# Kernel optimization log

Measured on AMD Instinct MI355X. Metric: run time of the kernel, lower is better.

Reference implementation:

```python
"""Hybrid autoregressive decoder trunk: one inference step serving a prompt group and a sample group with the same weights.

Layer i uses token mixer (i mod 3): 0 = Mamba-2 SSD, 1 = GLA, 2 = dilated sliding-window attention. Every layer is
  x = x + mixer(rmsnorm(x)); x = x + swiglu(rmsnorm(x)); final rmsnorm at the end. DEPTH = 4 -> A, B, C, A.

Inputs
  x_prompt        (BATCH, SEQ, D_MODEL)            new sequences, positions 0..SEQ-1
  x_sample        (DEC_BATCH, DEC_SEQ, D_MODEL)    new tokens at positions PAST_LEN..PAST_LEN+DEC_SEQ-1
  state_ssm       (N_SSM_LAYERS, DEC_BATCH, SSM_N_HEADS, SSM_HEAD_DIM, SSM_D_STATE)  SSD recurrent state
  state_ssm_conv  (N_SSM_LAYERS, DEC_BATCH, SSM_CONV-1, SSM_CONV_DIM)  last pre-conv x/B/C rows
  state_gla       (N_GLA_LAYERS, DEC_BATCH, GLA_N_HEADS, GLA_HEAD_K, GLA_HEAD_V)  GLA matrix state
  cache_kv_g{0,1,2} (N_ATT_LAYERS, DEC_BATCH, min(W_g, PAST_LEN), 2, ATT_HEADS_PER_GROUP, ATT_HEAD_DIM)
                  contiguous window buffers (k, v after rotary) of the last min(W_g, PAST_LEN) positions, W = 128/512/2048
  then the weights (stacked over the layers of each kind).

Output tuple
  (y_prompt (BATCH, SEQ, D), y_sample (DEC_BATCH, DEC_SEQ, D),
   ssm_prompt (N_SSM, BATCH, H, P, N), ssm_sample (N_SSM, DEC_BATCH, H, P, N),
   conv_prompt (N_SSM, BATCH, 3, CONV_DIM), conv_sample (N_SSM, DEC_BATCH, 3, CONV_DIM),
   gla_prompt (N_GLA, BATCH, 4, 128, 256), gla_sample (N_GLA, DEC_BATCH, 4, 128, 256),
   kv_g0_prompt (N_ATT, BATCH, min(128, SEQ), 2, 4, 64), kv_g0_sample (N_ATT, DEC_BATCH, min(128, PAST_LEN+DEC_SEQ), 2, 4, 64),
   kv_g1_prompt, kv_g1_sample (window 512), kv_g2_prompt, kv_g2_sample (window 2048))
"""
import jax
import jax.numpy as jnp
from jax import lax

D_MODEL = 1024
BATCH = 2
SEQ = 8192
DEPTH = 4
DEC_BATCH = 32
DEC_SEQ = 4
PAST_LEN = 8192

N_MIXERS = 3
NORM_EPS = 1e-6
D_FF = -(-(8 * D_MODEL) // (3 * 256)) * 256

SSM_D_INNER = 2 * D_MODEL
SSM_HEAD_DIM = 64
SSM_N_HEADS = SSM_D_INNER // SSM_HEAD_DIM
SSM_N_GROUPS = 4
SSM_D_STATE = 128
SSM_CONV = 4
SSM_CHUNK = 128
SSM_CONV_DIM = SSM_D_INNER + 2 * SSM_N_GROUPS * SSM_D_STATE
SSM_IN_DIM = SSM_D_INNER + SSM_CONV_DIM + SSM_N_HEADS

GLA_N_HEADS = 4
GLA_DK = D_MODEL // 2
GLA_DV = D_MODEL
GLA_HEAD_K = GLA_DK // GLA_N_HEADS
GLA_HEAD_V = GLA_DV // GLA_N_HEADS
GLA_GATE_RANK = 16
GLA_GATE_NORM = 16.0
GLA_CHUNK = 32
GLA_IN_DIM = 2 * GLA_DK + 2 * GLA_DV + GLA_GATE_RANK

ATT_GROUPS = ((128, 1), (512, 4), (2048, 16))
ATT_HEADS_PER_GROUP = 4
ATT_HEAD_DIM = 64
ATT_N_HEADS = ATT_HEADS_PER_GROUP * len(ATT_GROUPS)
ATT_ROT_DIM = ATT_HEAD_DIM // 4
ROPE_THETA = 500000.0
ATT_BLOCK = 128

N_SSM_LAYERS = len(range(0, DEPTH, N_MIXERS))
N_GLA_LAYERS = len(range(1, DEPTH, N_MIXERS))
N_ATT_LAYERS = len(range(2, DEPTH, N_MIXERS))


def rmsnorm(x, g):
    xf = x.astype(jnp.float32)
    inv = lax.rsqrt(jnp.mean(xf * xf, axis=-1, keepdims=True) + NORM_EPS)
    return (xf * inv).astype(x.dtype) * g


def swiglu(x, w_gate, w_up, w_down):
    return (jax.nn.silu(x @ w_gate) * (x @ w_up)) @ w_down


def causal_dwconv(x, buf, w, b):
    xp = jnp.concatenate([buf, x], axis=1)
    L = x.shape[1]
    y = b
    for t in range(SSM_CONV):
        y = y + xp[:, t:t + L] * w[t]
    return y, xp[:, -(SSM_CONV - 1):]


def segsum(a):
    T = a.shape[-1]
    cs = jnp.cumsum(a, axis=-1)
    diff = cs[..., :, None] - cs[..., None, :]
    lower = jnp.arange(T)[:, None] >= jnp.arange(T)[None, :]
    return jnp.where(lower, diff, -jnp.inf)


def ssd_scan(x, dt, A, Bm, Cm, h0, chunk):
    b, l, H, P = x.shape
    G, N = Bm.shape[-2:]
    hg = H // G
    c = l // chunk
    xdt = (x * dt[..., None].astype(x.dtype)).reshape(b, c, chunk, G, hg, P)
    a = (A * dt).reshape(b, c, chunk, G, hg).transpose(0, 3, 4, 1, 2)
    Bc = Bm.reshape(b, c, chunk, G, N)
    Cc = Cm.reshape(b, c, chunk, G, N)
    a_cs = jnp.cumsum(a, axis=-1)
    Ldec = jnp.exp(segsum(a)).astype(x.dtype)
    CB = jnp.einsum('bcqgn,bcsgn->bgcqs', Cc, Bc)
    y_diag = jnp.einsum('bgcqs,bghcqs,bcsghp->bcqghp', CB, Ldec, xdt)
    decay_st = jnp.exp(a_cs[..., -1:] - a_cs).astype(x.dtype)
    st = jnp.einsum('bcqgn,bghcq,bcqghp->bcghpn', Bc, decay_st, xdt)
    st = jnp.concatenate([h0.reshape(b, 1, G, hg, P, N).astype(st.dtype), st], axis=1)
    a_last = jnp.pad(a_cs[..., -1], ((0, 0), (0, 0), (0, 0), (1, 0)))
    dchunk = jnp.exp(segsum(a_last)).astype(x.dtype)
    new_st = jnp.einsum('bghzc,bcghpn->bzghpn', dchunk, st)
    st_in, h_final = new_st[:, :-1], new_st[:, -1]
    y_off = jnp.einsum('bcqgn,bcghpn,bghcq->bcqghp', Cc, st_in, jnp.exp(a_cs).astype(x.dtype))
    y = (y_diag + y_off).reshape(b, l, H, P)
    return y, h_final.reshape(b, H, P, N)


def mamba2_mixer(h, conv_buf, ssm_state, w_in, conv_w, conv_b, dt_bias, a_log, d_skip, norm_w, w_out, chunk):
    b, l, _ = h.shape
    z, xbc, dt = jnp.split(h @ w_in, [SSM_D_INNER, SSM_D_INNER + SSM_CONV_DIM], axis=-1)
    xbc, conv_new = causal_dwconv(xbc, conv_buf, conv_w, conv_b)
    xbc = jax.nn.silu(xbc)
    xs, Bm, Cm = jnp.split(xbc, [SSM_D_INNER, SSM_D_INNER + SSM_N_GROUPS * SSM_D_STATE], axis=-1)
    xs = xs.reshape(b, l, SSM_N_HEADS, SSM_HEAD_DIM)
    Bm = Bm.reshape(b, l, SSM_N_GROUPS, SSM_D_STATE)
    Cm = Cm.reshape(b, l, SSM_N_GROUPS, SSM_D_STATE)
    dt = jax.nn.softplus((dt + dt_bias).astype(jnp.float32))
    A = -jnp.exp(a_log.astype(jnp.float32))
    y, ssm_new = ssd_scan(xs, dt, A, Bm, Cm, ssm_state, chunk)
    y = (y + xs * d_skip[:, None]).reshape(b, l, SSM_D_INNER) * jax.nn.silu(z)
    y = rmsnorm(y.reshape(b, l, SSM_N_GROUPS, -1), norm_w.reshape(SSM_N_GROUPS, -1)).reshape(b, l, SSM_D_INNER)
    return y @ w_out, conv_new, ssm_new.astype(ssm_state.dtype)


def gla_chunk_scan(q, k, v, log_a, s0, chunk):
    b, l, H, _ = q.shape
    c = l // chunk
    causal = jnp.arange(chunk)[:, None] >= jnp.arange(chunk)[None, :]

    def to_chunks(t):
        return t.reshape(b, c, chunk, H, t.shape[-1]).swapaxes(0, 1)

    def step(S, inp):
        qc, kc, vc, gc = inp
        bcum = jnp.cumsum(gc, axis=1)
        q_t = qc * jnp.exp(bcum).astype(qc.dtype)
        k_t = kc * jnp.exp(-bcum).astype(kc.dtype)
        att = jnp.where(causal, jnp.einsum('bqhk,bshk->bhqs', q_t, k_t), 0.0)
        o = jnp.einsum('bhqs,bshv->bqhv', att, vc) + jnp.einsum('bqhk,bhkv->bqhv', q_t, S)
        b_last = bcum[:, -1]
        k_dec = kc * jnp.exp(b_last[:, None] - bcum).astype(kc.dtype)
        S_new = S * jnp.exp(b_last)[..., None].astype(S.dtype) + jnp.einsum('bqhk,bqhv->bhkv', k_dec, vc)
        return S_new.astype(S.dtype), o

    S, o = lax.scan(step, s0, (to_chunks(q), to_chunks(k), to_chunks(v), to_chunks(log_a)))
    return o.swapaxes(0, 1).reshape(b, l, H, v.shape[-1]), S


def gla_mixer(h, s0, w_in, w_gate, gate_bias, norm_w, w_out, chunk):
    b, l, _ = h.shape
    q, k, v, r, g_low = jnp.split(h @ w_in, [GLA_DK, 2 * GLA_DK, 2 * GLA_DK + GLA_DV, 2 * GLA_DK + 2 * GLA_DV], axis=-1)
    log_a = jax.nn.log_sigmoid((g_low @ w_gate + gate_bias).astype(jnp.float32)) / GLA_GATE_NORM
    hk = lambda t: t.reshape(b, l, GLA_N_HEADS, GLA_HEAD_K)
    o, s_new = gla_chunk_scan(hk(q) * GLA_HEAD_K ** -0.5, hk(k), v.reshape(b, l, GLA_N_HEADS, GLA_HEAD_V),
                              hk(log_a), s0, chunk)
    o = rmsnorm(o, norm_w).reshape(b, l, GLA_DV) * jax.nn.silu(r)
    return o @ w_out, s_new


def rope_partial(x, pos):
    inv_freq = ROPE_THETA ** (-jnp.arange(0, ATT_ROT_DIM, 2, dtype=jnp.float32) / ATT_ROT_DIM)
    ang = pos.astype(jnp.float32)[:, None] * inv_freq
    cos, sin = jnp.cos(ang)[:, None, :], jnp.sin(ang)[:, None, :]
    half = ATT_ROT_DIM // 2
    x1, x2, rest = x[..., :half], x[..., half:ATT_ROT_DIM], x[..., ATT_ROT_DIM:]
    rot = jnp.concatenate([x1 * cos - x2 * sin, x2 * cos + x1 * sin], axis=-1).astype(x.dtype)
    return jnp.concatenate([rot, rest], axis=-1)


def masked_softmax_stats(s, valid):
    s = jnp.where(valid, s, -jnp.inf)
    mx = jnp.max(s, axis=-1, keepdims=True)
    p = jnp.exp(s - mx)
    den = jnp.sum(p, axis=-1, keepdims=True)
    return p / den, (mx + jnp.log(den))[..., 0]


def dilated_window_prompt(q, kv, window, dilation):
    b, l, hg, dh = q.shape
    m = l // dilation
    span = window // dilation
    N = b * dilation

    def by_residue(t):
        t = t.reshape((b, m, dilation) + t.shape[2:])
        return jnp.moveaxis(t, 2, 1).reshape((N, m) + t.shape[3:])

    def pad_seq(t, front, back):
        return jnp.pad(t, [(0, 0), (front, back)] + [(0, 0)] * (t.ndim - 2))

    qs, kvs = by_residue(q), by_residue(kv)
    nb = -(-m // ATT_BLOCK)
    mp = nb * ATT_BLOCK
    qb = pad_seq(qs, 0, mp - m).reshape(N, nb, ATT_BLOCK, hg, dh)
    kvp = pad_seq(kvs, ATT_BLOCK, mp - m).reshape(N, nb + 1, ATT_BLOCK, 2, hg, dh)
    kvb = jnp.concatenate([kvp[:, :-1], kvp[:, 1:]], axis=2)
    s = jnp.einsum('nbqhd,nbkhd->nbhqk', qb, kvb[:, :, :, 0]).astype(jnp.float32) * ATT_HEAD_DIM ** -0.5
    qi = jnp.arange(ATT_BLOCK)[:, None]
    kj = jnp.arange(2 * ATT_BLOCK)[None, :]
    dist = ATT_BLOCK + qi - kj
    key_pos = jnp.arange(nb)[:, None, None] * ATT_BLOCK - ATT_BLOCK + kj[None]
    valid = (dist >= 0)[None] & (dist <= span)[None] & (key_pos >= 0)
    p, lse = masked_softmax_stats(s, valid[None, :, None])
    o = jnp.einsum('nbhqk,nbkhd->nbqhd', p.astype(q.dtype), kvb[:, :, :, 1])
    o = o.reshape(N, mp, hg, dh)[:, :m].reshape(b, dilation, m, hg, dh)
    o = jnp.moveaxis(o, 1, 2).reshape(b, l, hg, dh)
    lse = lse.transpose(0, 1, 3, 2).reshape(N, mp, hg)[:, :m].reshape(b, dilation, m, hg)
    lse = jnp.moveaxis(lse, 1, 2).reshape(b, l, hg)
    return o, lse


def dilated_window_sample(q, kv_new, kv_buf, window, dilation):
    L = kv_buf.shape[1]
    s_len = q.shape[1]
    kvx = jnp.concatenate([kv_buf, kv_new], axis=1)
    span = window // dilation
    idx = L + jnp.arange(s_len)[:, None] - dilation * jnp.arange(span + 1)[None, :]
    valid = idx >= 0
    g = kvx[:, jnp.maximum(idx, 0)]
    sc = jnp.einsum('bshd,bsjhd->bshj', q, g[:, :, :, 0]).astype(jnp.float32) * ATT_HEAD_DIM ** -0.5
    p, lse = masked_softmax_stats(sc, valid[None, :, None, :])
    o = jnp.einsum('bshj,bsjhd->bshd', p.astype(q.dtype), g[:, :, :, 1])
    keep = min(window, L + s_len)
    return o, lse, kvx[:, -keep:]


def dilated_attn_mixer(h, pos, kv_bufs, w_qkv, w_out):
    b, l, _ = h.shape
    qkv = (h @ w_qkv).reshape(b, l, 3, ATT_N_HEADS, ATT_HEAD_DIM)
    q = rope_partial(qkv[:, :, 0], pos)
    k = rope_partial(qkv[:, :, 1], pos)
    v = qkv[:, :, 2]
    outs, lses, new_kv = [], [], []
    for gi, (window, dilation) in enumerate(ATT_GROUPS):
        hs = slice(gi * ATT_HEADS_PER_GROUP, (gi + 1) * ATT_HEADS_PER_GROUP)
        kv = jnp.stack([k[:, :, hs], v[:, :, hs]], axis=2)
        if kv_bufs is None:
            o, lse = dilated_window_prompt(q[:, :, hs], kv, window, dilation)
            new_kv.append(kv[:, -min(window, l):])
        else:
            o, lse, kv_upd = dilated_window_sample(q[:, :, hs], kv, kv_bufs[gi], window, dilation)
            new_kv.append(kv_upd)
        outs.append(o)
        lses.append(lse)
    alpha = jax.nn.softmax(jnp.stack(lses, axis=0), axis=0)
    mixed = jnp.concatenate([o * alpha[gi][..., None].astype(o.dtype) for gi, o in enumerate(outs)], axis=2)
    return mixed.reshape(b, l, ATT_N_HEADS * ATT_HEAD_DIM) @ w_out, new_kv


def setup_inputs(seed: int = 0) -> dict:
    key = jax.random.key(seed)
    k = jax.random.split(key, 32)
    nrm = lambda kk, shape, scale: jax.random.normal(kk, shape, jnp.float32) * scale
    u = jax.random.uniform(k[16], (N_SSM_LAYERS, SSM_N_HEADS), jnp.float32)
    dt0 = jnp.exp(u * (jnp.log(0.1) - jnp.log(0.001)) + jnp.log(0.001))
    kv_shape = lambda w: (N_ATT_LAYERS, DEC_BATCH, min(w, PAST_LEN), 2, ATT_HEADS_PER_GROUP, ATT_HEAD_DIM)
    return {
        'x_prompt': nrm(k[0], (BATCH, SEQ, D_MODEL), 1.0),
        'x_sample': nrm(k[1], (DEC_BATCH, DEC_SEQ, D_MODEL), 1.0),
        'state_ssm': nrm(k[2], (N_SSM_LAYERS, DEC_BATCH, SSM_N_HEADS, SSM_HEAD_DIM, SSM_D_STATE), 0.1),
        'state_ssm_conv': nrm(k[3], (N_SSM_LAYERS, DEC_BATCH, SSM_CONV - 1, SSM_CONV_DIM), 1.0),
        'state_gla': nrm(k[4], (N_GLA_LAYERS, DEC_BATCH, GLA_N_HEADS, GLA_HEAD_K, GLA_HEAD_V), 0.1),
        'cache_kv_g0': nrm(k[5], kv_shape(ATT_GROUPS[0][0]), 1.0),
        'cache_kv_g1': nrm(k[6], kv_shape(ATT_GROUPS[1][0]), 1.0),
        'cache_kv_g2': nrm(k[7], kv_shape(ATT_GROUPS[2][0]), 1.0),
        'norm_mix': 1.0 + nrm(k[8], (DEPTH, D_MODEL), 0.02),
        'norm_ffn': 1.0 + nrm(k[9], (DEPTH, D_MODEL), 0.02),
        'ffn_gate': nrm(k[10], (DEPTH, D_MODEL, D_FF), D_MODEL ** -0.5),
        'ffn_up': nrm(k[11], (DEPTH, D_MODEL, D_FF), D_MODEL ** -0.5),
        'ffn_down': nrm(k[12], (DEPTH, D_FF, D_MODEL), D_FF ** -0.5),
        'ssm_w_in': nrm(k[13], (N_SSM_LAYERS, D_MODEL, SSM_IN_DIM), D_MODEL ** -0.5),
        'ssm_conv_w': nrm(k[14], (N_SSM_LAYERS, SSM_CONV, SSM_CONV_DIM), SSM_CONV ** -0.5),
        'ssm_conv_b': nrm(k[15], (N_SSM_LAYERS, SSM_CONV_DIM), 0.01),
        'ssm_dt_bias': dt0 + jnp.log(-jnp.expm1(-dt0)),
        'ssm_a_log': jnp.log(jax.random.uniform(k[17], (N_SSM_LAYERS, SSM_N_HEADS), jnp.float32, 1.0, 16.0)),
        'ssm_d': 1.0 + nrm(k[18], (N_SSM_LAYERS, SSM_N_HEADS), 0.1),
        'ssm_norm': 1.0 + nrm(k[19], (N_SSM_LAYERS, SSM_D_INNER), 0.02),
        'ssm_w_out': nrm(k[20], (N_SSM_LAYERS, SSM_D_INNER, D_MODEL), SSM_D_INNER ** -0.5),
        'gla_w_in': nrm(k[21], (N_GLA_LAYERS, D_MODEL, GLA_IN_DIM), D_MODEL ** -0.5),
        'gla_w_gate': nrm(k[22], (N_GLA_LAYERS, GLA_GATE_RANK, GLA_DK), GLA_GATE_RANK ** -0.5),
        'gla_gate_bias': nrm(k[23], (N_GLA_LAYERS, GLA_DK), 0.1),
        'gla_norm': 1.0 + nrm(k[24], (N_GLA_LAYERS, GLA_HEAD_V), 0.02),
        'gla_w_out': nrm(k[25], (N_GLA_LAYERS, GLA_DV, D_MODEL), GLA_DV ** -0.5),
        'att_w_qkv': nrm(k[26], (N_ATT_LAYERS, D_MODEL, 3 * ATT_N_HEADS * ATT_HEAD_DIM), D_MODEL ** -0.5),
        'att_w_out': nrm(k[27], (N_ATT_LAYERS, ATT_N_HEADS * ATT_HEAD_DIM, D_MODEL), (ATT_N_HEADS * ATT_HEAD_DIM) ** -0.5),
        'norm_final': 1.0 + nrm(k[28], (D_MODEL,), 0.02),
    }


def reference(x_prompt, x_sample, state_ssm, state_ssm_conv, state_gla, cache_kv_g0, cache_kv_g1, cache_kv_g2,
              norm_mix, norm_ffn, ffn_gate, ffn_up, ffn_down,
              ssm_w_in, ssm_conv_w, ssm_conv_b, ssm_dt_bias, ssm_a_log, ssm_d, ssm_norm, ssm_w_out,
              gla_w_in, gla_w_gate, gla_gate_bias, gla_norm, gla_w_out,
              att_w_qkv, att_w_out, norm_final):
    bp, lp = x_prompt.shape[:2]
    ls = x_sample.shape[1]
    pos_p = jnp.arange(lp)
    pos_s = PAST_LEN + jnp.arange(ls)
    xp, xs = x_prompt, x_sample
    att_caches = (cache_kv_g0, cache_kv_g1, cache_kv_g2)
    ssm_p, ssm_s, conv_p, conv_s, gla_p, gla_s = [], [], [], [], [], []
    kv_p, kv_s = [[], [], []], [[], [], []]
    for i in range(DEPTH):
        m, j = i % N_MIXERS, i // N_MIXERS
        hp = rmsnorm(xp, norm_mix[i])
        hs = rmsnorm(xs, norm_mix[i])
        if m == 0:
            w = (ssm_w_in[j], ssm_conv_w[j], ssm_conv_b[j], ssm_dt_bias[j], ssm_a_log[j], ssm_d[j], ssm_norm[j], ssm_w_out[j])
            conv0 = jnp.zeros((bp, SSM_CONV - 1, SSM_CONV_DIM), hp.dtype)
            h0 = jnp.zeros((bp, SSM_N_HEADS, SSM_HEAD_DIM, SSM_D_STATE), hp.dtype)
            op, cp, sp = mamba2_mixer(hp, conv0, h0, *w, chunk=min(SSM_CHUNK, lp))
            os_, cs, ss = mamba2_mixer(hs, state_ssm_conv[j], state_ssm[j], *w, chunk=ls)
            conv_p.append(cp); conv_s.append(cs); ssm_p.append(sp); ssm_s.append(ss)
        elif m == 1:
            w = (gla_w_in[j], gla_w_gate[j], gla_gate_bias[j], gla_norm[j], gla_w_out[j])
            s0 = jnp.zeros((bp, GLA_N_HEADS, GLA_HEAD_K, GLA_HEAD_V), hp.dtype)
            op, sp = gla_mixer(hp, s0, *w, chunk=min(GLA_CHUNK, lp))
            os_, ss = gla_mixer(hs, state_gla[j], *w, chunk=ls)
            gla_p.append(sp); gla_s.append(ss)
        else:
            op, nkp = dilated_attn_mixer(hp, pos_p, None, att_w_qkv[j], att_w_out[j])
            os_, nks = dilated_attn_mixer(hs, pos_s, [c[j] for c in att_caches], att_w_qkv[j], att_w_out[j])
            for gi in range(len(ATT_GROUPS)):
                kv_p[gi].append(nkp[gi]); kv_s[gi].append(nks[gi])
        xp = xp + op
        xs = xs + os_
        xp = xp + swiglu(rmsnorm(xp, norm_ffn[i]), ffn_gate[i], ffn_up[i], ffn_down[i])
        xs = xs + swiglu(rmsnorm(xs, norm_ffn[i]), ffn_gate[i], ffn_up[i], ffn_down[i])
    y_prompt = rmsnorm(xp, norm_final)
    y_sample = rmsnorm(xs, norm_final)
    return (y_prompt, y_sample,
            jnp.stack(ssm_p), jnp.stack(ssm_s), jnp.stack(conv_p), jnp.stack(conv_s),
            jnp.stack(gla_p), jnp.stack(gla_s),
            jnp.stack(kv_p[0]), jnp.stack(kv_s[0]), jnp.stack(kv_p[1]), jnp.stack(kv_s[1]),
            jnp.stack(kv_p[2]), jnp.stack(kv_s[2]))
```

## Files before the change

kernel.hip:

```cpp
#include <hip/hip_runtime.h>
#include <hip/hip_cooperative_groups.h>
#include <cstdio>
#include <cstring>
namespace cg = cooperative_groups;

#ifndef ONE_LAUNCH
#define ONE_LAUNCH 1
#endif

typedef unsigned short bf16_t;
typedef short bf16x8 __attribute__((ext_vector_type(8)));
typedef float f32x16 __attribute__((ext_vector_type(16)));
typedef float f32x4 __attribute__((ext_vector_type(4)));
typedef unsigned u32x4 __attribute__((ext_vector_type(4)));
#define DEVI __device__ __forceinline__

constexpr int D = 1024, TP = 16384, TS = 128, T = TP + TS, SEQ = 8192, DFF = 2816;
constexpr int SSM_IN = 5152, SSM_INP = 5248, DI = 2048, CONVD = 3072;
constexpr int GLA_IN = 3088, GLA_INP = 3200;
constexpr int QKVD = 2304, ATTD = 768;
constexpr float EPS = 1e-6f;

constexpr size_t O_YP = 0, O_YS = O_YP + (size_t)TP * D, O_SSMP = O_YS + (size_t)TS * D, O_SSMS = O_SSMP + 2ull * 2 * 262144,
                 O_CONVP = O_SSMS + 2ull * 32 * 262144, O_CONVS = O_CONVP + 2ull * 2 * 3 * CONVD, O_GLAP = O_CONVS + 2ull * 32 * 3 * CONVD,
                 O_GLAS = O_GLAP + 2ull * 4 * 32768, O_KV0P = O_GLAS + 32ull * 4 * 32768, O_KV0S = O_KV0P + 2ull * 128 * 512,
                 O_KV1P = O_KV0S + 32ull * 128 * 512, O_KV1S = O_KV1P + 2ull * 512 * 512, O_KV2P = O_KV1S + 32ull * 512 * 512,
                 O_KV2S = O_KV2P + 2ull * 2048 * 512, O_END = O_KV2S + 32ull * 2048 * 512;

constexpr size_t al(size_t x) { return (x + 255) & ~(size_t)255; }
constexpr size_t W_SSM_IN = 0, W_SSM_OUT = W_SSM_IN + 2ull * SSM_INP * D * 2, W_GLA_IN = W_SSM_OUT + 2ull * D * DI * 2,
                 W_GLA_OUT = W_GLA_IN + (size_t)GLA_INP * D * 2, W_ATT_QKV = W_GLA_OUT + (size_t)D * D * 2, W_ATT_OUT = W_ATT_QKV + (size_t)QKVD * D * 2,
                 W_FFN_GU = W_ATT_OUT + (size_t)D * ATTD * 2, W_FFN_DN = W_FFN_GU + 4ull * 2 * DFF * D * 2, W_END = W_FFN_DN + 4ull * D * DFF * 2;
constexpr size_t B_HB = al(W_END), B_R3 = B_HB + (size_t)T * D * 2, B_R4 = B_R3 + (size_t)T * DI * 2, B_R5 = B_R4 + (size_t)T * CONVD * 2,
                 B_R6 = B_R5 + (size_t)T * CONVD * 2, B_DT = B_R6 + 67108864ull, B_DTS = B_DT + (size_t)T * 32 * 4, B_ACS = B_DTS + (size_t)T * 32 * 4,
                 B_GLOW = B_ACS + (size_t)T * 32 * 4, B_BAR = al(B_GLOW + (size_t)T * 16 * 4), B_END = B_BAR + 16384;

struct WDesc { const float* src; const float* gain; bf16_t* dst; int K, N, Npad, mode, tile0, gmod, pad; };
constexpr int NWD = 20;
struct Params {
    const float* in[29];
    float* out;
    unsigned char* ws;
    WDesc wd[NWD];
    int wtiles, nphase;
    unsigned char prog[64][2];
};

constexpr int LDS_BYTES = 79872;
__shared__ __attribute__((aligned(16))) unsigned char smem[LDS_BYTES];

DEVI int tidx() { int t = threadIdx.x; asm volatile("" : "+v"(t)); return t; }
DEVI int bidx() { int b = blockIdx.x; asm volatile("" : "+s"(b)); return b; }
DEVI unsigned short f2bf(float f) { unsigned u = __float_as_uint(f); u += 0x7fffu + ((u >> 16) & 1u); return (unsigned short)(u >> 16); }
DEVI float bf2f(unsigned short h) { return __uint_as_float(((unsigned)h) << 16); }
DEVI unsigned pack2(float a, float b) { return (unsigned)f2bf(a) | ((unsigned)f2bf(b) << 16); }
DEVI float silu_f(float x) { return x / (1.f + __expf(-x)); }
DEVI float softplus_f(float x) { return x > 20.f ? x : log1pf(__expf(x)); }
DEVI float logsigmoid_f(float x) { return fminf(x, 0.f) - log1pf(__expf(-fabsf(x))); }
DEVI float wave_sum(float v) { for (int o = 32; o > 0; o >>= 1) v += __shfl_xor(v, o); return v; }
DEVI float wave_max(float v) { for (int o = 32; o > 0; o >>= 1) v = fmaxf(v, __shfl_xor(v, o)); return v; }
DEVI bf16x8 ldsfrag(const bf16_t* base, int row, int stride, int k) { return *(const bf16x8*)(base + row * stride + k); }
DEVI f32x16 mfma32(bf16x8 a, bf16x8 b, f32x16 c) { return __builtin_amdgcn_mfma_f32_32x32x16_bf16(a, b, c, 0, 0, 0); }
DEVI void unpack8(uint4 v, float* f) {
    f[0] = __uint_as_float(v.x << 16); f[1] = __uint_as_float(v.x & 0xffff0000u); f[2] = __uint_as_float(v.y << 16); f[3] = __uint_as_float(v.y & 0xffff0000u);
    f[4] = __uint_as_float(v.z << 16); f[5] = __uint_as_float(v.z & 0xffff0000u); f[6] = __uint_as_float(v.w << 16); f[7] = __uint_as_float(v.w & 0xffff0000u);
}
DEVI void unpack4(uint2 v, float* f) {
    f[0] = __uint_as_float(v.x << 16); f[1] = __uint_as_float(v.x & 0xffff0000u); f[2] = __uint_as_float(v.y << 16); f[3] = __uint_as_float(v.y & 0xffff0000u);
}


#define XB_TMO      128
#define XB_XCNT(j)  (256  + 64 * (j))
#define XB_XSUB(j)  (1280 + 64 * (j))
#define XB_XGEN(j)  (2304 + 64 * (j))
#define XB_TOP      3328
#define XB_TOPGEN   3392
#define XCD_BAR_WORDS 3456
#define XB_SPIN_CAP (1u << 22)
#define LAS __attribute__((address_space(3)))
DEVI unsigned xb_ld(unsigned* p)              { return __hip_atomic_load(p, __ATOMIC_RELAXED, __HIP_MEMORY_SCOPE_AGENT); }
DEVI unsigned xb_add(unsigned* p, unsigned v) { return __hip_atomic_fetch_add(p, v, __ATOMIC_RELAXED, __HIP_MEMORY_SCOPE_AGENT); }
DEVI unsigned xb_xcc_id() { return (unsigned)__builtin_amdgcn_s_getreg((3 << 11) | 20) & 0xFu; }
#define XB_SPIN(cond, bar) do { unsigned _sp = 0; while (cond) { __builtin_amdgcn_s_sleep(1); \
    if ((++_sp & 255u) == 0u) { if (xb_ld(&(bar)[XB_TMO])) break; if (_sp > XB_SPIN_CAP) { atomicAdd(&(bar)[XB_TMO], 1u); break; } } } } while (0)
struct XcdBarrier { unsigned* bar; unsigned x; volatile LAS unsigned* st; };
DEVI XcdBarrier xcd_barrier_post(unsigned* bar, volatile LAS unsigned* st) {
    XcdBarrier b; b.bar = bar; b.x = xb_xcc_id(); b.st = st;
    if (threadIdx.x == 0) (void)xb_add(&bar[XB_XCNT(b.x)], 1u);
    return b;
}
DEVI void xcd_barrier_complete(unsigned* bar, unsigned x, unsigned& nloc, unsigned& nx) {
    const unsigned G = gridDim.x * gridDim.y * gridDim.z;
    unsigned sum, cnt, mine, sp = 0u;
    for (;;) {
        sum = 0u; cnt = 0u; mine = 0u;
#pragma unroll
        for (unsigned j = 0; j < 16; ++j) { const unsigned c = xb_ld(&bar[XB_XCNT(j)]); sum += c; cnt += (c > 0u) ? 1u : 0u; mine = (j == x) ? c : mine; }
        if (sum == G) break;
        __builtin_amdgcn_s_sleep(1);
        if ((++sp & 255u) == 0u) { if (xb_ld(&bar[XB_TMO])) break; if (sp > XB_SPIN_CAP) { atomicAdd(&bar[XB_TMO], 1u); break; } }
    }
    nloc = mine > 0u ? mine : 1u; nx = cnt > 0u ? cnt : 1u;
}
DEVI void xcd_barrier(const XcdBarrier& b) {
    asm volatile("s_waitcnt vmcnt(0)" ::: "memory");
    __syncthreads();
    if (threadIdx.x == 0) {
        unsigned* bar = b.bar;
        __builtin_amdgcn_s_waitcnt(0);
        unsigned nloc = b.st[0], nx = b.st[1];
        if (nloc == 0u) { xcd_barrier_complete(bar, b.x, nloc, nx); b.st[0] = nloc; b.st[1] = nx; }
        const unsigned old = xb_add(&bar[XB_XSUB(b.x)], 1u);
        const unsigned gen = old / nloc;
        if (old + 1u == (gen + 1u) * nloc) {
            __builtin_amdgcn_fence(__ATOMIC_RELEASE, "agent");
            asm volatile("s_waitcnt vmcnt(0)" ::: "memory");
            const unsigned og = xb_add(&bar[XB_TOP], 1u);
            const unsigned tg = og / nx;
            if (og + 1u == (tg + 1u) * nx) xb_add(&bar[XB_TOPGEN], 1u);
            else XB_SPIN(xb_ld(&bar[XB_TOPGEN]) == tg, bar);
            __builtin_amdgcn_fence(__ATOMIC_ACQUIRE, "agent");
            xb_add(&bar[XB_XGEN(b.x)], 1u);
            asm volatile("s_waitcnt vmcnt(0)" ::: "memory");
        } else {
            XB_SPIN(xb_ld(&bar[XB_XGEN(b.x)]) == gen, bar);
            __builtin_amdgcn_fence(__ATOMIC_ACQUIRE, "agent");
            asm volatile("s_waitcnt vmcnt(0)" ::: "memory");
        }
    }
    __syncthreads();
}

__device__ void convert_weights(const Params& p) {
    float* tile = (float*)smem;
    const int tid = tidx();
    for (int it = bidx(); it < p.wtiles; it += gridDim.x) {
        int di = 0;
        for (int i = 1; i < NWD; ++i) if (it >= p.wd[i].tile0) di = i;
        const WDesc& d = p.wd[di];
        const int lt = it - d.tile0, nkt = d.K / 64, ntile = lt / nkt, ktile = lt % nkt;
        const int n0 = ntile * 64, k0 = ktile * 64;
        __syncthreads();
        {
            const int nn = tid & 63, n = n0 + nn;
            for (int kk = tid >> 6; kk < 64; kk += 4) {
                float v = 0.f;
                if (n < d.N) { v = d.src[(size_t)(k0 + kk) * d.N + n]; if (d.gain) v *= d.gain[(k0 + kk) % d.gmod]; }
                tile[kk * 65 + nn] = v;
            }
        }
        __syncthreads();
        {
            const int r = tid >> 2, seg = tid & 3, n = n0 + r;
            int drow = n;
            if (d.mode) { const int t = n >> 6, c = n & 63; drow = t * 128 + (c >> 5) * 64 + (d.mode == 2 ? 32 : 0) + (c & 31); }
            unsigned w[8];
#pragma unroll
            for (int e = 0; e < 8; ++e) w[e] = pack2(tile[(seg * 16 + 2 * e) * 65 + r], tile[(seg * 16 + 2 * e + 1) * 65 + r]);
            uint4* dp = (uint4*)(d.dst + (size_t)drow * d.K + k0 + seg * 16);
            dp[0] = make_uint4(w[0], w[1], w[2], w[3]); dp[1] = make_uint4(w[4], w[5], w[6], w[7]);
        }
    }
}

__device__ void copy_caches(const Params& p) {
    const size_t gtid = (size_t)bidx() * blockDim.x + tidx(), gsz = (size_t)gridDim.x * blockDim.x;
    const int Ws[3] = {128, 512, 2048};
    const size_t oo[3] = {O_KV0S, O_KV1S, O_KV2S};
#pragma unroll
    for (int g = 0; g < 3; ++g) {
        const int W = Ws[g];
        const size_t per = (size_t)(W - 4) * 128, tot = 32 * per;
        const float4* src = (const float4*)p.in[5 + g];
        float4* dst = (float4*)(p.out + oo[g]);
        for (size_t i = gtid; i < tot; i += gsz) {
            const size_t sb = i / per, rem = i % per;
            dst[sb * W * 128 + rem] = src[(sb * W + 4) * 128 + rem];
        }
    }
}

__device__ void norm_phase(const Params& p, int mode) {
    const int lane = tidx() & 63, wv = (bidx() * blockDim.x + tidx()) >> 6, nw = (gridDim.x * blockDim.x) >> 6;
    float* X = p.out;
    bf16_t* Hb = (bf16_t*)(p.ws + B_HB);
    for (int r = wv; r < T; r += nw) {
        const float* src = mode == 0 ? (r < TP ? p.in[0] + (size_t)r * D : p.in[1] + (size_t)(r - TP) * D) : X + (size_t)r * D;
        float4 v[4]; float ss = 0.f;
#pragma unroll
        for (int i = 0; i < 4; ++i) { v[i] = ((const float4*)src)[i * 64 + lane]; ss += v[i].x * v[i].x + v[i].y * v[i].y + v[i].z * v[i].z + v[i].w * v[i].w; }
        ss = wave_sum(ss);
        const float inv = rsqrtf(ss * (1.f / D) + EPS);
        if (mode == 2) {
            const float4* g = (const float4*)p.in[28];
#pragma unroll
            for (int i = 0; i < 4; ++i) { float4 gg = g[i * 64 + lane]; ((float4*)(X + (size_t)r * D))[i * 64 + lane] = make_float4(v[i].x * inv * gg.x, v[i].y * inv * gg.y, v[i].z * inv * gg.z, v[i].w * inv * gg.w); }
        } else {
#pragma unroll
            for (int i = 0; i < 4; ++i) {
                if (mode == 0) ((float4*)(X + (size_t)r * D))[i * 64 + lane] = v[i];
                ((uint2*)(Hb + (size_t)r * D))[i * 64 + lane] = make_uint2(pack2(v[i].x * inv, v[i].y * inv), pack2(v[i].z * inv, v[i].w * inv));
            }
        }
    }
}

enum { EPI_SSM_IN = 0, EPI_GLA_IN = 1, EPI_ATT_IN = 2, EPI_RESADD = 3, EPI_SWIGLU = 4 };
constexpr int GST = 72;

template <int EPI>
__device__ void gemm_phase(const Params& p, const bf16_t* __restrict__ A, const bf16_t* __restrict__ Bt, int K, int nN) {
    const int tid = tidx(), lane = tid & 63, wave = tid >> 6, wm = wave >> 1, wn = wave & 1, l31 = lane & 31, lh = lane >> 5;
    bf16_t* sA = (bf16_t*)smem; bf16_t* sB = sA + 128 * GST;
    const int nM = T / 128, ntiles = nM * nN, nk = K / 64;
    for (int tile = bidx(); tile < ntiles; tile += gridDim.x) {
        const int mt = tile / nN, nt = tile % nN;
        const bf16_t* Ag = A + (size_t)mt * 128 * K; const bf16_t* Bg = Bt + (size_t)nt * 128 * K;
        f32x16 acc[2][2];
#pragma unroll
        for (int i = 0; i < 2; ++i)
#pragma unroll
            for (int j = 0; j < 2; ++j)
#pragma unroll
                for (int e = 0; e < 16; ++e) acc[i][j][e] = 0.f;
        u32x4 ra[4], rb[4];
#pragma unroll
        for (int i = 0; i < 4; ++i) { const int v = tid + 256 * i, row = v >> 3, cv = v & 7; ra[i] = *(const u32x4*)(Ag + (size_t)row * K + cv * 8); rb[i] = *(const u32x4*)(Bg + (size_t)row * K + cv * 8); }
        for (int kt = 0; kt < nk; ++kt) {
            __syncthreads();
#pragma unroll
            for (int i = 0; i < 4; ++i) { const int v = tid + 256 * i, row = v >> 3, cv = v & 7; *(u32x4*)(sA + row * GST + cv * 8) = ra[i]; *(u32x4*)(sB + row * GST + cv * 8) = rb[i]; }
            __syncthreads();
            const int kn = (kt + 1 < nk) ? kt + 1 : kt;
#pragma unroll
            for (int i = 0; i < 4; ++i) { const int v = tid + 256 * i, row = v >> 3, cv = v & 7; ra[i] = *(const u32x4*)(Ag + (size_t)row * K + kn * 64 + cv * 8); rb[i] = *(const u32x4*)(Bg + (size_t)row * K + kn * 64 + cv * 8); }
#pragma unroll
            for (int ks = 0; ks < 4; ++ks) {
                bf16x8 a[2], b[2];
#pragma unroll
                for (int i = 0; i < 2; ++i) { a[i] = ldsfrag(sA, 64 * wm + 32 * i + l31, GST, ks * 16 + 8 * lh); b[i] = ldsfrag(sB, 64 * wn + 32 * i + l31, GST, ks * 16 + 8 * lh); }
#pragma unroll
                for (int i = 0; i < 2; ++i)
#pragma unroll
                    for (int j = 0; j < 2; ++j) acc[i][j] = mfma32(b[j], a[i], acc[i][j]);
            }
        }
#pragma unroll
        for (int i = 0; i < 2; ++i) {
            const int row = mt * 128 + 64 * wm + 32 * i + l31;
            if (EPI == EPI_SWIGLU) {
                bf16_t* H = (bf16_t*)(p.ws + B_R4);
#pragma unroll
                for (int rg = 0; rg < 4; ++rg) {
                    const int hc = nt * 64 + wn * 32 + 8 * rg + 4 * lh;
                    float o[4];
#pragma unroll
                    for (int e = 0; e < 4; ++e) o[e] = silu_f(acc[i][0][4 * rg + e]) * acc[i][1][4 * rg + e];
                    *(uint2*)(H + (size_t)row * DFF + hc) = make_uint2(pack2(o[0], o[1]), pack2(o[2], o[3]));
                }
            } else {
#pragma unroll
                for (int j = 0; j < 2; ++j)
#pragma unroll
                    for (int rg = 0; rg < 4; ++rg) {
                        const int col = nt * 128 + 64 * wn + 32 * j + 8 * rg + 4 * lh;
                        const float v0 = acc[i][j][4 * rg], v1 = acc[i][j][4 * rg + 1], v2 = acc[i][j][4 * rg + 2], v3 = acc[i][j][4 * rg + 3];
                        if (EPI == EPI_RESADD) {
                            float4* xp = (float4*)(p.out + (size_t)row * D + col);
                            float4 x = *xp; x.x += v0; x.y += v1; x.z += v2; x.w += v3; *xp = x;
                        } else if (EPI == EPI_SSM_IN) {
                            const uint2 pk = make_uint2(pack2(v0, v1), pack2(v2, v3));
                            if (col < DI) *(uint2*)((bf16_t*)(p.ws + B_R3) + (size_t)row * DI + col) = pk;
                            else if (col < DI + CONVD) *(uint2*)((bf16_t*)(p.ws + B_R4) + (size_t)row * CONVD + (col - DI)) = pk;
                            else if (col < SSM_IN) *(float4*)((float*)(p.ws + B_DT) + (size_t)row * 32 + (col - DI - CONVD)) = make_float4(v0, v1, v2, v3);
                        } else if (EPI == EPI_GLA_IN) {
                            if (col < 3072) *(uint2*)((bf16_t*)(p.ws + B_R4) + (size_t)row * 3072 + col) = make_uint2(pack2(v0, v1), pack2(v2, v3));
                            else if (col < GLA_IN) *(float4*)((float*)(p.ws + B_GLOW) + (size_t)row * 16 + (col - 3072)) = make_float4(v0, v1, v2, v3);
                        } else {
                            *(uint2*)((bf16_t*)(p.ws + B_R4) + (size_t)row * QKVD + col) = make_uint2(pack2(v0, v1), pack2(v2, v3));
                        }
                    }
            }
        }
    }
}

__device__ void ssm_conv_phase(const Params& p, int j) {
    const bf16_t* raw = (const bf16_t*)(p.ws + B_R4);
    bf16_t* act = (bf16_t*)(p.ws + B_R5);
    const float* cw = p.in[14] + (size_t)j * 4 * CONVD; const float* cb = p.in[15] + (size_t)j * CONVD;
    const float* sbuf = p.in[3] + (size_t)j * 32 * 3 * CONVD;
    float* convp = p.out + O_CONVP + (size_t)j * 2 * 3 * CONVD; float* convs = p.out + O_CONVS + (size_t)j * 32 * 3 * CONVD;
    const size_t gtid = (size_t)bidx() * blockDim.x + tidx(), gsz = (size_t)gridDim.x * blockDim.x;
    const size_t tot = (size_t)T * (CONVD / 8);
    for (size_t it = gtid; it < tot; it += gsz) {
        const int t = (int)(it / (CONVD / 8)), c8 = (int)(it % (CONVD / 8)) * 8;
        int pos, sb = 0; bool samp = t >= TP;
        if (samp) { sb = (t - TP) >> 2; pos = (t - TP) & 3; } else pos = t & (SEQ - 1);
        float accv[8], xr[4][8];
#pragma unroll
        for (int e = 0; e < 8; ++e) accv[e] = cb[c8 + e];
#pragma unroll
        for (int d = 0; d < 4; ++d) {
            if (pos - d >= 0) unpack8(*(const uint4*)(raw + (size_t)(t - d) * CONVD + c8), xr[d]);
            else if (samp) {
                const float* bp = sbuf + ((size_t)sb * 3 + (3 + pos - d)) * CONVD + c8;
#pragma unroll
                for (int e = 0; e < 8; ++e) xr[d][e] = bp[e];
            } else {
#pragma unroll
                for (int e = 0; e < 8; ++e) xr[d][e] = 0.f;
            }
            const float* wp = cw + (size_t)(3 - d) * CONVD + c8;
#pragma unroll
            for (int e = 0; e < 8; ++e) accv[e] += xr[d][e] * wp[e];
        }
        unsigned w[4];
#pragma unroll
        for (int e = 0; e < 4; ++e) w[e] = pack2(silu_f(accv[2 * e]), silu_f(accv[2 * e + 1]));
        *(uint4*)(act + (size_t)t * CONVD + c8) = make_uint4(w[0], w[1], w[2], w[3]);
        if (!samp && pos >= SEQ - 3) {
            float* o = convp + ((size_t)(t >> 13) * 3 + (pos - (SEQ - 3))) * CONVD + c8;
#pragma unroll
            for (int e = 0; e < 8; ++e) o[e] = xr[0][e];
        }
        if (samp && pos >= 1) {
            float* o = convs + ((size_t)sb * 3 + (pos - 1)) * CONVD + c8;
#pragma unroll
            for (int e = 0; e < 8; ++e) o[e] = xr[0][e];
        }
    }
    const float* DT = (const float*)(p.ws + B_DT); float* DTS = (float*)(p.ws + B_DTS); float* ACS = (float*)(p.ws + B_ACS);
    const float* dtb = p.in[16] + j * 32; const float* alog = p.in[17] + j * 32;
    for (size_t it = gtid; it < 128 * 32 + TS * 32; it += gsz) {
        if (it < 128 * 32) {
            const int c = (int)(it >> 5), h = (int)(it & 31);
            const float Ah = -__expf(alog[h]), bh = dtb[h]; float run = 0.f;
            for (int q = 0; q < 128; ++q) { const size_t o = (size_t)(c * 128 + q) * 32 + h; const float d = softplus_f(DT[o] + bh); DTS[o] = d; run += Ah * d; ACS[o] = run; }
        } else {
            const int r = (int)(it - 128 * 32), h = r & 31; const size_t o = (size_t)(TP + (r >> 5)) * 32 + h;
            const float d = softplus_f(DT[o] + dtb[h]); DTS[o] = d; ACS[o] = -__expf(alog[h]) * d;
        }
    }
}

constexpr int SST = 136;
__device__ void ssm_state_phase(const Params& p, int j) {
    const bf16_t* act = (const bf16_t*)(p.ws + B_R5);
    const float* DTS = (const float*)(p.ws + B_DTS); const float* ACS = (const float*)(p.ws + B_ACS);
    bf16_t* ST = (bf16_t*)(p.ws + B_R6);
    const int tid = tidx(), lane = tid & 63, wave = tid >> 6, l31 = lane & 31, lh = lane >> 5;
    bf16_t* sBt = (bf16_t*)smem;
    bf16_t* sXt = sBt + 128 * SST;
    float* sw = (float*)(sXt + 64 * SST);
    const int nprompt = 128 * 4, nitems = nprompt + 32 * 4;
    for (int item = bidx(); item < nitems; item += gridDim.x) {
        if (item < nprompt) {
            const int c = item >> 2, g = item & 3, t0 = c * 128;
            __syncthreads();
            for (int idx = tid; idx < 128 * 16; idx += 256) {
                const int q = idx >> 4, n8 = (idx & 15) * 8;
                const uint4 v = *(const uint4*)(act + (size_t)(t0 + q) * CONVD + DI + g * 128 + n8);
                const unsigned short* s = (const unsigned short*)&v;
#pragma unroll
                for (int e = 0; e < 8; ++e) sBt[(n8 + e) * SST + q] = s[e];
            }
            for (int hh = 0; hh < 8; ++hh) {
                const int h = g * 8 + hh;
                __syncthreads();
                if (tid < 128) sw[tid] = DTS[(size_t)(t0 + tid) * 32 + h] * __expf(ACS[(size_t)(t0 + 127) * 32 + h] - ACS[(size_t)(t0 + tid) * 32 + h]);
                __syncthreads();
                for (int idx = tid; idx < 128 * 8; idx += 256) {
                    const int q = idx >> 3, p8 = (idx & 7) * 8;
                    float f[8]; unpack8(*(const uint4*)(act + (size_t)(t0 + q) * CONVD + h * 64 + p8), f);
                    const float w = sw[q];
#pragma unroll
                    for (int e = 0; e < 8; ++e) sXt[(p8 + e) * SST + q] = f2bf(f[e] * w);
                }
                __syncthreads();
                f32x16 acc[2];
#pragma unroll
                for (int i = 0; i < 2; ++i)
#pragma unroll
                    for (int e = 0; e < 16; ++e) acc[i][e] = 0.f;
#pragma unroll
                for (int ks = 0; ks < 8; ++ks) {
                    const bf16x8 a = ldsfrag(sBt, 32 * wave + l31, SST, ks * 16 + 8 * lh);
#pragma unroll
                    for (int i = 0; i < 2; ++i) acc[i] = mfma32(a, ldsfrag(sXt, 32 * i + l31, SST, ks * 16 + 8 * lh), acc[i]);
                }
#pragma unroll
                for (int i = 0; i < 2; ++i)
#pragma unroll
                    for (int rg = 0; rg < 4; ++rg) {
                        const int n = 32 * wave + 8 * rg + 4 * lh, pp = 32 * i + l31;
                        *(uint2*)(ST + (((size_t)c * 32 + h) * 64 + pp) * 128 + n) = make_uint2(pack2(acc[i][4 * rg], acc[i][4 * rg + 1]), pack2(acc[i][4 * rg + 2], acc[i][4 * rg + 3]));
                    }
            }
        } else {
            const int sb = (item - nprompt) >> 2, g = (item - nprompt) & 3, pp = tid >> 2, nq = tid & 3;
            const float* st_in = p.in[2] + (size_t)j * 32 * 262144; float* st_out = p.out + O_SSMS + (size_t)j * 32 * 262144;
            const bf16_t* Z = (const bf16_t*)(p.ws + B_R3); bf16_t* Y = (bf16_t*)(p.ws + B_R4);
            const float* dsk = p.in[18] + j * 32;
            float* red = (float*)smem;
            float ssq[4] = {0.f, 0.f, 0.f, 0.f};
            __syncthreads();
            for (int hh = 0; hh < 8; ++hh) {
                const int h = g * 8 + hh;
                const size_t sbase = (((size_t)sb * 32 + h) * 64 + pp) * 128;
                float hs[32];
#pragma unroll
                for (int i = 0; i < 8; ++i) { const float4 v = *(const float4*)(st_in + sbase + 4 * nq + 16 * i); hs[4 * i] = v.x; hs[4 * i + 1] = v.y; hs[4 * i + 2] = v.z; hs[4 * i + 3] = v.w; }
                const float Dh = dsk[h];
#pragma unroll
                for (int s = 0; s < 4; ++s) {
                    const int tok = TP + sb * 4 + s;
                    const float dt = DTS[(size_t)tok * 32 + h], dA = __expf(ACS[(size_t)tok * 32 + h]);
                    const float x = bf2f(act[(size_t)tok * CONVD + h * 64 + pp]), xdt = x * dt;
                    float yp = 0.f;
#pragma unroll
                    for (int i = 0; i < 8; ++i) {
                        float bf[4], cf[4];
                        unpack4(*(const uint2*)(act + (size_t)tok * CONVD + DI + g * 128 + 4 * nq + 16 * i), bf);
                        unpack4(*(const uint2*)(act + (size_t)tok * CONVD + DI + 512 + g * 128 + 4 * nq + 16 * i), cf);
#pragma unroll
                        for (int e = 0; e < 4; ++e) { hs[4 * i + e] = dA * hs[4 * i + e] + xdt * bf[e]; yp += hs[4 * i + e] * cf[e]; }
                    }
                    yp += __shfl_xor(yp, 1); yp += __shfl_xor(yp, 2);
                    float y = yp + Dh * x;
                    y *= silu_f(bf2f(Z[(size_t)tok * DI + h * 64 + pp]));
                    if (nq == 0) { ssq[s] += y * y; Y[(size_t)tok * DI + h * 64 + pp] = f2bf(y); }
                }
#pragma unroll
                for (int i = 0; i < 8; ++i) *(float4*)(st_out + sbase + 4 * nq + 16 * i) = make_float4(hs[4 * i], hs[4 * i + 1], hs[4 * i + 2], hs[4 * i + 3]);
            }
#pragma unroll
            for (int s = 0; s < 4; ++s) red[s * 256 + tid] = ssq[s];
            __syncthreads();
            for (int o = 128; o > 0; o >>= 1) {
                if (tid < o) {
#pragma unroll
                    for (int s = 0; s < 4; ++s) red[s * 256 + tid] += red[s * 256 + tid + o];
                }
                __syncthreads();
            }
            if (nq == 0) {
#pragma unroll
                for (int s = 0; s < 4; ++s) {
                    const float inv = rsqrtf(red[s * 256] * (1.f / 512.f) + EPS);
                    const int tok = TP + sb * 4 + s;
                    for (int hh = 0; hh < 8; ++hh) { bf16_t* yp = Y + (size_t)tok * DI + (g * 8 + hh) * 64 + pp; *yp = f2bf(bf2f(*yp) * inv); }
                }
            }
            __syncthreads();
        }
    }
}

__device__ void ssm_scan_phase(const Params& p, int j) {
    bf16_t* ST = (bf16_t*)(p.ws + B_R6);
    const float* ACS = (const float*)(p.ws + B_ACS);
    float* outp = p.out + O_SSMP + (size_t)j * 2 * 262144;
    const int gtid = bidx() * blockDim.x + tidx(), gsz = gridDim.x * blockDim.x;
    for (int it = gtid; it < 2 * 32 * 2048; it += gsz) {
        const int b = it >> 16, h = (it >> 11) & 31, e4 = (it & 2047) * 4;
        float s0 = 0.f, s1 = 0.f, s2 = 0.f, s3 = 0.f;
#pragma unroll 8
        for (int cc = 0; cc < 64; ++cc) {
            const int c = b * 64 + cc;
            uint2* ptr = (uint2*)(ST + ((size_t)c * 32 + h) * 8192 + e4);
            float f[4]; unpack4(*ptr, f);
            *ptr = make_uint2(pack2(s0, s1), pack2(s2, s3));
            const float dec = __expf(ACS[(size_t)(c * 128 + 127) * 32 + h]);
            s0 = dec * s0 + f[0]; s1 = dec * s1 + f[1]; s2 = dec * s2 + f[2]; s3 = dec * s3 + f[3];
        }
        *(float4*)(outp + ((size_t)b * 32 + h) * 8192 + e4) = make_float4(s0, s1, s2, s3);
    }
}

__device__ void ssm_out_phase(const Params& p, int j) {
    const bf16_t* act = (const bf16_t*)(p.ws + B_R5);
    const float* DTS = (const float*)(p.ws + B_DTS); const float* ACS = (const float*)(p.ws + B_ACS);
    const bf16_t* ST = (const bf16_t*)(p.ws + B_R6); const bf16_t* Z = (const bf16_t*)(p.ws + B_R3);
    bf16_t* Y = (bf16_t*)(p.ws + B_R4);
    const float* dsk = p.in[18] + j * 32;
    const int tid = tidx(), lane = tid & 63, wave = tid >> 6, l31 = lane & 31, lh = lane >> 5;
    bf16_t* RA = (bf16_t*)smem;
    bf16_t* RB = RA + 128 * SST;
    float* sacs = (float*)(RB + 128 * SST);
    float* sdts = sacs + 1024;
    for (int item = bidx(); item < 512; item += gridDim.x) {
        const int c = item >> 2, g = item & 3, t0 = c * 128;
        __syncthreads();
        for (int idx = tid; idx < 128 * 16; idx += 256) {
            const int q = idx >> 4, n8 = (idx & 15) * 8;
            *(uint4*)(RB + q * SST + n8) = *(const uint4*)(act + (size_t)(t0 + q) * CONVD + DI + g * 128 + n8);
            *(uint4*)(RA + q * SST + n8) = *(const uint4*)(act + (size_t)(t0 + q) * CONVD + DI + 512 + g * 128 + n8);
        }
        for (int idx = tid; idx < 1024; idx += 256) {
            const int hh = idx >> 7, q = idx & 127;
            sacs[idx] = ACS[(size_t)(t0 + q) * 32 + g * 8 + hh]; sdts[idx] = DTS[(size_t)(t0 + q) * 32 + g * 8 + hh];
        }
        __syncthreads();
        f32x16 X[4]; bf16x8 cf[8];
#pragma unroll
        for (int st = 0; st < 4; ++st)
#pragma unroll
            for (int e = 0; e < 16; ++e) X[st][e] = 0.f;
#pragma unroll
        for (int ks = 0; ks < 8; ++ks) {
            cf[ks] = ldsfrag(RA, 32 * wave + l31, SST, ks * 16 + 8 * lh);
#pragma unroll
            for (int st = 0; st < 4; ++st) X[st] = mfma32(ldsfrag(RB, 32 * st + l31, SST, ks * 16 + 8 * lh), cf[ks], X[st]);
        }
        const int q = 32 * wave + l31;
        float ssq = 0.f;
        for (int hh = 0; hh < 8; ++hh) {
            const int h = g * 8 + hh;
            __syncthreads();
            for (int idx = tid; idx < 128 * 8; idx += 256) {
                const int s = idx >> 3, p8 = (idx & 7) * 8;
                float f[8]; unpack8(*(const uint4*)(act + (size_t)(t0 + s) * CONVD + h * 64 + p8), f);
                const float w = sdts[hh * 128 + s];
#pragma unroll
                for (int e = 0; e < 8; ++e) RA[(p8 + e) * SST + s] = f2bf(f[e] * w);
            }
            for (int idx = tid; idx < 64 * 16; idx += 256) {
                const int pp = idx >> 4, n8 = (idx & 15) * 8;
                *(uint4*)(RA + (64 + pp) * SST + n8) = *(const uint4*)(ST + (((size_t)c * 32 + h) * 64 + pp) * 128 + n8);
            }
            const float aq = sacs[hh * 128 + q];
#pragma unroll
            for (int st = 0; st < 4; ++st)
#pragma unroll
                for (int rg = 0; rg < 4; ++rg) {
                    const int s0 = 32 * st + 8 * rg + 4 * lh;
                    float m[4];
#pragma unroll
                    for (int e = 0; e < 4; ++e) { const int s = s0 + e; m[e] = (s <= q) ? X[st][4 * rg + e] * __expf(aq - sacs[hh * 128 + s]) : 0.f; }
                    *(uint2*)(RB + q * SST + s0) = make_uint2(pack2(m[0], m[1]), pack2(m[2], m[3]));
                }
            __syncthreads();
            f32x16 ad[2], ao[2];
#pragma unroll
            for (int i = 0; i < 2; ++i)
#pragma unroll
                for (int e = 0; e < 16; ++e) { ad[i][e] = 0.f; ao[i][e] = 0.f; }
#pragma unroll
            for (int ks = 0; ks < 8; ++ks) {
                const bf16x8 mb = ldsfrag(RB, q, SST, ks * 16 + 8 * lh);
#pragma unroll
                for (int i = 0; i < 2; ++i) {
                    ad[i] = mfma32(ldsfrag(RA, 32 * i + l31, SST, ks * 16 + 8 * lh), mb, ad[i]);
                    ao[i] = mfma32(ldsfrag(RA, 64 + 32 * i + l31, SST, ks * 16 + 8 * lh), cf[ks], ao[i]);
                }
            }
            const float eq = __expf(aq), Dh = dsk[h];
            const size_t trow = (size_t)(t0 + q);
#pragma unroll
            for (int i = 0; i < 2; ++i)
#pragma unroll
                for (int rg = 0; rg < 4; ++rg) {
                    const int pc = h * 64 + 32 * i + 8 * rg + 4 * lh;
                    float xf[4], zf[4], y[4];
                    unpack4(*(const uint2*)(act + trow * CONVD + pc), xf);
                    unpack4(*(const uint2*)(Z + trow * DI + pc), zf);
#pragma unroll
                    for (int e = 0; e < 4; ++e) { y[e] = (ad[i][4 * rg + e] + eq * ao[i][4 * rg + e] + Dh * xf[e]) * silu_f(zf[e]); ssq += y[e] * y[e]; }
                    *(uint2*)(Y + trow * DI + pc) = make_uint2(pack2(y[0], y[1]), pack2(y[2], y[3]));
                }
        }
        ssq += __shfl_xor(ssq, 32);
        const float inv = rsqrtf(ssq * (1.f / 512.f) + EPS);
        const size_t trow = (size_t)(t0 + q);
        for (int hh = 0; hh < 8; ++hh)
#pragma unroll
            for (int i = 0; i < 2; ++i)
#pragma unroll
                for (int rg = 0; rg < 4; ++rg) {
                    uint2* yp = (uint2*)(Y + trow * DI + (g * 8 + hh) * 64 + 32 * i + 8 * rg + 4 * lh);
                    float f[4]; unpack4(*yp, f);
                    *yp = make_uint2(pack2(f[0] * inv, f[1] * inv), pack2(f[2] * inv, f[3] * inv));
                }
    }
}

constexpr int GCH = 64;
__device__ void gla_gate_phase(const Params& p) {
    const float* GLOW = (const float*)(p.ws + B_GLOW); float* BC = (float*)(p.ws + B_HB);
    const float* wg = p.in[22]; const float* gb = p.in[23];
    const int tid = tidx();
    const int nitems = TP / GCH + 32;
    for (int item = bidx(); item < nitems; item += gridDim.x) {
        int t0, len;
        if (item < TP / GCH) { t0 = item * GCH; len = GCH; } else { t0 = TP + (item - TP / GCH) * 4; len = 4; }
        float w0[16], w1[16];
#pragma unroll
        for (int r = 0; r < 16; ++r) { w0[r] = wg[r * 512 + tid]; w1[r] = wg[r * 512 + 256 + tid]; }
        const float b0 = gb[tid], b1 = gb[256 + tid];
        float r0 = 0.f, r1 = 0.f;
        for (int q = 0; q < len; ++q) {
            const float* gl = GLOW + (size_t)(t0 + q) * 16;
            float a0 = b0, a1 = b1;
#pragma unroll
            for (int r = 0; r < 16; ++r) { const float gv = gl[r]; a0 += gv * w0[r]; a1 += gv * w1[r]; }
            r0 += logsigmoid_f(a0) * (1.f / 16.f); r1 += logsigmoid_f(a1) * (1.f / 16.f);
            BC[(size_t)(t0 + q) * 512 + tid] = r0; BC[(size_t)(t0 + q) * 512 + 256 + tid] = r1;
        }
    }
}

constexpr int QST = 72;
__device__ void gla_state_phase(const Params& p) {
    const bf16_t* QK = (const bf16_t*)(p.ws + B_R4);
    const float* BC = (const float*)(p.ws + B_HB);
    bf16_t* U = (bf16_t*)(p.ws + B_R6);
    const int tid = tidx(), lane = tid & 63, wave = tid >> 6, l31 = lane & 31, lh = lane >> 5;
    bf16_t* sVt = (bf16_t*)smem;
    bf16_t* sKt = sVt + 256 * QST;
    const int nprompt = (TP / GCH) * 4, nitems = nprompt + 128;
    for (int item = bidx(); item < nitems; item += gridDim.x) {
        __syncthreads();
        if (item < nprompt) {
            const int c = item >> 2, h = item & 3, t0 = c * GCH;
            for (int idx = tid; idx < GCH * 32; idx += 256) {
                const int q = idx >> 5, v8 = (idx & 31) * 8;
                const uint4 v = *(const uint4*)(QK + (size_t)(t0 + q) * 3072 + 1024 + h * 256 + v8);
                const unsigned short* s = (const unsigned short*)&v;
#pragma unroll
                for (int e = 0; e < 8; ++e) sVt[(v8 + e) * QST + q] = s[e];
            }
            for (int idx = tid; idx < GCH * 16; idx += 256) {
                const int q = idx >> 4, k8 = (idx & 15) * 8;
                float f[8]; unpack8(*(const uint4*)(QK + (size_t)(t0 + q) * 3072 + 512 + h * 128 + k8), f);
                const float* bl = BC + (size_t)(t0 + GCH - 1) * 512 + h * 128 + k8; const float* bq = BC + (size_t)(t0 + q) * 512 + h * 128 + k8;
#pragma unroll
                for (int e = 0; e < 8; ++e) sKt[(k8 + e) * QST + q] = f2bf(f[e] * __expf(bl[e] - bq[e]));
            }
            __syncthreads();
            f32x16 acc[2][4];
#pragma unroll
            for (int i = 0; i < 2; ++i)
#pragma unroll
                for (int kk = 0; kk < 4; ++kk)
#pragma unroll
                    for (int e = 0; e < 16; ++e) acc[i][kk][e] = 0.f;
#pragma unroll
            for (int ks = 0; ks < 4; ++ks) {
                bf16x8 vb[2];
#pragma unroll
                for (int i = 0; i < 2; ++i) vb[i] = ldsfrag(sVt, 64 * wave + 32 * i + l31, QST, ks * 16 + 8 * lh);
#pragma unroll
                for (int kk = 0; kk < 4; ++kk) {
                    const bf16x8 ka = ldsfrag(sKt, 32 * kk + l31, QST, ks * 16 + 8 * lh);
#pragma unroll
                    for (int i = 0; i < 2; ++i) acc[i][kk] = mfma32(ka, vb[i], acc[i][kk]);
                }
            }
#pragma unroll
            for (int i = 0; i < 2; ++i)
#pragma unroll
                for (int kk = 0; kk < 4; ++kk)
#pragma unroll
                    for (int rg = 0; rg < 4; ++rg) {
                        const int v = 64 * wave + 32 * i + l31, k = 32 * kk + 8 * rg + 4 * lh;
                        *(uint2*)(U + (((size_t)c * 4 + h) * 256 + v) * 128 + k) = make_uint2(pack2(acc[i][kk][4 * rg], acc[i][kk][4 * rg + 1]), pack2(acc[i][kk][4 * rg + 2], acc[i][kk][4 * rg + 3]));
                    }
        } else {
            const int sb = (item - nprompt) >> 2, h = (item - nprompt) & 3, v = tid;
            const float* s_in = p.in[4] + ((size_t)sb * 4 + h) * 32768; float* s_out = p.out + O_GLAS + ((size_t)sb * 4 + h) * 32768;
            bf16_t* OG = (bf16_t*)(p.ws + B_R3);
            float* sq = (float*)smem; float* sk = sq + 128; float* sa = sk + 128; float* red = sa + 128;
            float S[128];
#pragma unroll
            for (int k = 0; k < 128; ++k) S[k] = s_in[(size_t)k * 256 + v];
            for (int s = 0; s < 4; ++s) {
                const int tok = TP + sb * 4 + s;
                __syncthreads();
                if (tid < 128) {
                    sq[tid] = bf2f(QK[(size_t)tok * 3072 + h * 128 + tid]) * 0.08838834764831845f;
                    sk[tid] = bf2f(QK[(size_t)tok * 3072 + 512 + h * 128 + tid]);
                    const float bcur = BC[(size_t)tok * 512 + h * 128 + tid], bprev = s ? BC[(size_t)(tok - 1) * 512 + h * 128 + tid] : 0.f;
                    sa[tid] = __expf(bcur - bprev);
                }
                __syncthreads();
                const float vv = bf2f(QK[(size_t)tok * 3072 + 1024 + h * 256 + v]);
                float o = 0.f;
#pragma unroll
                for (int k = 0; k < 128; ++k) { S[k] = sa[k] * S[k] + sk[k] * vv; o += sq[k] * S[k]; }
                red[tid] = o * o;
                __syncthreads();
                for (int st = 128; st > 0; st >>= 1) { if (tid < st) red[tid] += red[tid + st]; __syncthreads(); }
                const float inv = rsqrtf(red[0] * (1.f / 256.f) + EPS);
                const float r = bf2f(QK[(size_t)tok * 3072 + 2048 + h * 256 + v]);
                OG[(size_t)tok * D + h * 256 + v] = f2bf(o * inv * silu_f(r));
            }
#pragma unroll
            for (int k = 0; k < 128; ++k) s_out[(size_t)k * 256 + v] = S[k];
        }
    }
}

__device__ void gla_scan_phase(const Params& p) {
    bf16_t* U = (bf16_t*)(p.ws + B_R6);
    const float* BC = (const float*)(p.ws + B_HB);
    float* outp = p.out + O_GLAP;
    const int gtid = bidx() * blockDim.x + tidx(), gsz = gridDim.x * blockDim.x;
    for (int it = gtid; it < 2 * 4 * 8192; it += gsz) {
        const int b = it >> 15, h = (it >> 13) & 3, v = (it >> 5) & 255, k4 = (it & 31) * 4;
        float s0 = 0.f, s1 = 0.f, s2 = 0.f, s3 = 0.f;
#pragma unroll 8
        for (int cc = 0; cc < SEQ / GCH; ++cc) {
            const int c = b * (SEQ / GCH) + cc;
            uint2* ptr = (uint2*)(U + (((size_t)c * 4 + h) * 256 + v) * 128 + k4);
            float f[4]; unpack4(*ptr, f);
            *ptr = make_uint2(pack2(s0, s1), pack2(s2, s3));
            const float4 bl = *(const float4*)(BC + (size_t)(c * GCH + GCH - 1) * 512 + h * 128 + k4);
            s0 = __expf(bl.x) * s0 + f[0]; s1 = __expf(bl.y) * s1 + f[1]; s2 = __expf(bl.z) * s2 + f[2]; s3 = __expf(bl.w) * s3 + f[3];
        }
        float* o = outp + (((size_t)b * 4 + h) * 128 + k4) * 256 + v;
        o[0] = s0; o[256] = s1; o[512] = s2; o[768] = s3;
    }
}

__device__ void gla_out_phase(const Params& p) {
    const bf16_t* QK = (const bf16_t*)(p.ws + B_R4);
    const float* BC = (const float*)(p.ws + B_HB);
    const bf16_t* U = (const bf16_t*)(p.ws + B_R6);
    bf16_t* OG = (bf16_t*)(p.ws + B_R3);
    const int tid = tidx(), lane = tid & 63, wave = tid >> 6, l31 = lane & 31, lh = lane >> 5;
    bf16_t* sQ = (bf16_t*)smem;
    bf16_t* sK = sQ + 64 * SST;
    bf16_t* sVt = sK + 64 * SST;
    float* sred = (float*)(sVt + 256 * QST);
    const int nitems = (TP / GCH) * 4;
    for (int item = bidx(); item < nitems; item += gridDim.x) {
        const int c = item >> 2, h = item & 3, t0 = c * GCH;
        __syncthreads();
        for (int idx = tid; idx < GCH * 16; idx += 256) {
            const int q = idx >> 4, k8 = (idx & 15) * 8;
            float fq[8], fk[8];
            unpack8(*(const uint4*)(QK + (size_t)(t0 + q) * 3072 + h * 128 + k8), fq);
            unpack8(*(const uint4*)(QK + (size_t)(t0 + q) * 3072 + 512 + h * 128 + k8), fk);
            const float* bq = BC + (size_t)(t0 + q) * 512 + h * 128 + k8;
            unsigned wq[4], wk[4];
#pragma unroll
            for (int e = 0; e < 4; ++e) {
                const float e0 = __expf(bq[2 * e]), e1 = __expf(bq[2 * e + 1]);
                wq[e] = pack2(fq[2 * e] * e0 * 0.08838834764831845f, fq[2 * e + 1] * e1 * 0.08838834764831845f);
                wk[e] = pack2(fk[2 * e] / e0, fk[2 * e + 1] / e1);
            }
            *(uint4*)(sQ + q * SST + k8) = make_uint4(wq[0], wq[1], wq[2], wq[3]);
            *(uint4*)(sK + q * SST + k8) = make_uint4(wk[0], wk[1], wk[2], wk[3]);
        }
        for (int idx = tid; idx < GCH * 32; idx += 256) {
            const int q = idx >> 5, v8 = (idx & 31) * 8;
            const uint4 v = *(const uint4*)(QK + (size_t)(t0 + q) * 3072 + 1024 + h * 256 + v8);
            const unsigned short* s = (const unsigned short*)&v;
#pragma unroll
            for (int e = 0; e < 8; ++e) sVt[(v8 + e) * QST + q] = s[e];
        }
        __syncthreads();
        const int qt = wave & 1, stl = wave >> 1;
        f32x16 at;
#pragma unroll
        for (int e = 0; e < 16; ++e) at[e] = 0.f;
#pragma unroll
        for (int ks = 0; ks < 8; ++ks) at = mfma32(ldsfrag(sK, 32 * stl + l31, SST, ks * 16 + 8 * lh), ldsfrag(sQ, 32 * qt + l31, SST, ks * 16 + 8 * lh), at);
        f32x16 acc[2][2];
#pragma unroll
        for (int i = 0; i < 2; ++i)
#pragma unroll
            for (int jq = 0; jq < 2; ++jq)
#pragma unroll
                for (int e = 0; e < 16; ++e) acc[i][jq][e] = 0.f;
        const bf16_t* Uc = U + ((size_t)c * 4 + h) * 32768;
#pragma unroll
        for (int ks = 0; ks < 8; ++ks) {
            bf16x8 qb[2];
#pragma unroll
            for (int jq = 0; jq < 2; ++jq) qb[jq] = ldsfrag(sQ, 32 * jq + l31, SST, ks * 16 + 8 * lh);
#pragma unroll
            for (int i = 0; i < 2; ++i) {
                const bf16x8 sa = *(const bf16x8*)(Uc + (size_t)(64 * wave + 32 * i + l31) * 128 + ks * 16 + 8 * lh);
#pragma unroll
                for (int jq = 0; jq < 2; ++jq) acc[i][jq] = mfma32(sa, qb[jq], acc[i][jq]);
            }
        }
        __syncthreads();
        bf16_t* sP = sK;
        {
            const int q = 32 * qt + l31;
#pragma unroll
            for (int rg = 0; rg < 4; ++rg) {
                const int s0 = 32 * stl + 8 * rg + 4 * lh;
                float m[4];
#pragma unroll
                for (int e = 0; e < 4; ++e) m[e] = (s0 + e <= q) ? at[4 * rg + e] : 0.f;
                *(uint2*)(sP + q * QST + s0) = make_uint2(pack2(m[0], m[1]), pack2(m[2], m[3]));
            }
        }
        __syncthreads();
#pragma unroll
        for (int ks = 0; ks < 4; ++ks) {
            bf16x8 pb[2];
#pragma unroll
            for (int jq = 0; jq < 2; ++jq) pb[jq] = ldsfrag(sP, 32 * jq + l31, QST, ks * 16 + 8 * lh);
#pragma unroll
            for (int i = 0; i < 2; ++i) {
                const bf16x8 va = ldsfrag(sVt, 64 * wave + 32 * i + l31, QST, ks * 16 + 8 * lh);
#pragma unroll
                for (int jq = 0; jq < 2; ++jq) acc[i][jq] = mfma32(va, pb[jq], acc[i][jq]);
            }
        }
        float ss[2] = {0.f, 0.f};
#pragma unroll
        for (int jq = 0; jq < 2; ++jq)
#pragma unroll
            for (int i = 0; i < 2; ++i)
#pragma unroll
                for (int e = 0; e < 16; ++e) ss[jq] += acc[i][jq][e] * acc[i][jq][e];
#pragma unroll
        for (int jq = 0; jq < 2; ++jq) { ss[jq] += __shfl_xor(ss[jq], 32); if (lh == 0) sred[wave * 64 + 32 * jq + l31] = ss[jq]; }
        __syncthreads();
#pragma unroll
        for (int jq = 0; jq < 2; ++jq) {
            const int q = 32 * jq + l31;
            const float tot = sred[q] + sred[64 + q] + sred[128 + q] + sred[192 + q];
            const float inv = rsqrtf(tot * (1.f / 256.f) + EPS);
            const size_t trow = (size_t)(t0 + q);
#pragma unroll
            for (int i = 0; i < 2; ++i)
#pragma unroll
                for (int rg = 0; rg < 4; ++rg) {
                    const int vc = h * 256 + 64 * wave + 32 * i + 8 * rg + 4 * lh;
                    float rf[4]; unpack4(*(const uint2*)(QK + trow * 3072 + 2048 + vc), rf);
                    float o[4];
#pragma unroll
                    for (int e = 0; e < 4; ++e) o[e] = acc[i][jq][4 * rg + e] * inv * silu_f(rf[e]);
                    *(uint2*)(OG + trow * D + vc) = make_uint2(pack2(o[0], o[1]), pack2(o[2], o[3]));
                }
        }
    }
}

__device__ void att_rope_phase(const Params& p) {
    bf16_t* QKV = (bf16_t*)(p.ws + B_R4);
    const int gtid = bidx() * blockDim.x + tidx(), gsz = gridDim.x * blockDim.x;
    const int Ws[3] = {128, 512, 2048};
    const size_t op[3] = {O_KV0P, O_KV1P, O_KV2P}, os[3] = {O_KV0S, O_KV1S, O_KV2S};
    for (int it = gtid; it < T * 12; it += gsz) {
        const int t = it / 12, hd = it % 12, g = hd >> 2, hg = hd & 3;
        const bool samp = t >= TP;
        const int pos = samp ? SEQ + ((t - TP) & 3) : (t & (SEQ - 1));
        float cs[8], sn[8];
#pragma unroll
        for (int i = 0; i < 8; ++i) { const float fr = powf(500000.f, -(float)i * 0.125f); sincosf((float)pos * fr, &sn[i], &cs[i]); }
        bf16_t* qp = QKV + (size_t)t * QKVD + hd * 64; bf16_t* kp = qp + 768; const bf16_t* vp = qp + 1536;
        float kf[64];
        {
            float f[16];
            unpack8(*(const uint4*)qp, f); unpack8(*(const uint4*)(qp + 8), f + 8);
            unsigned w[8];
#pragma unroll
            for (int i = 0; i < 4; ++i) {
                w[i] = pack2(f[2 * i] * cs[2 * i] - f[2 * i + 8] * sn[2 * i], f[2 * i + 1] * cs[2 * i + 1] - f[2 * i + 9] * sn[2 * i + 1]);
                w[4 + i] = pack2(f[2 * i + 8] * cs[2 * i] + f[2 * i] * sn[2 * i], f[2 * i + 9] * cs[2 * i + 1] + f[2 * i + 1] * sn[2 * i + 1]);
            }
            *(uint4*)qp = make_uint4(w[0], w[1], w[2], w[3]); *(uint4*)(qp + 8) = make_uint4(w[4], w[5], w[6], w[7]);
        }
#pragma unroll
        for (int i = 0; i < 8; ++i) unpack8(*(const uint4*)(kp + 8 * i), kf + 8 * i);
        {
            float r[16];
#pragma unroll
            for (int i = 0; i < 8; ++i) { r[i] = kf[i] * cs[i] - kf[i + 8] * sn[i]; r[i + 8] = kf[i + 8] * cs[i] + kf[i] * sn[i]; }
            unsigned w[8];
#pragma unroll
            for (int i = 0; i < 8; ++i) { w[i] = pack2(r[2 * i], r[2 * i + 1]); kf[2 * i] = bf2f(f2bf(r[2 * i])); kf[2 * i + 1] = bf2f(f2bf(r[2 * i + 1])); }
            *(uint4*)kp = make_uint4(w[0], w[1], w[2], w[3]); *(uint4*)(kp + 8) = make_uint4(w[4], w[5], w[6], w[7]);
        }
        const int W = Ws[g];
        float* dst = nullptr;
        if (!samp) { const int b = t >> 13, tp = t & (SEQ - 1); if (tp >= SEQ - W) dst = p.out + op[g] + (((size_t)b * W + (tp - (SEQ - W))) * 2) * 256 + hg * 64; }
        else { const int sb = (t - TP) >> 2, s = (t - TP) & 3; dst = p.out + os[g] + (((size_t)sb * W + (W - 4 + s)) * 2) * 256 + hg * 64; }
        if (dst) {
#pragma unroll
            for (int i = 0; i < 16; ++i) ((float4*)dst)[i] = make_float4(kf[4 * i], kf[4 * i + 1], kf[4 * i + 2], kf[4 * i + 3]);
#pragma unroll
            for (int i = 0; i < 8; ++i) { float f[8]; unpack8(*(const uint4*)(vp + 8 * i), f); ((float4*)(dst + 256))[2 * i] = make_float4(f[0], f[1], f[2], f[3]); ((float4*)(dst + 256))[2 * i + 1] = make_float4(f[4], f[5], f[6], f[7]); }
        }
    }
}

__device__ void att_phase(const Params& p) {
    const bf16_t* QKV = (const bf16_t*)(p.ws + B_R4);
    bf16_t* AO = (bf16_t*)(p.ws + B_R3);
    const int lane = tidx() & 63, wib = tidx() >> 6;
    const int wv = (bidx() * blockDim.x + tidx()) >> 6, nw = (gridDim.x * blockDim.x) >> 6;
    float* sq = (float*)smem + wib * 256;
    float* sp = sq + 64;
    const int dil[3] = {1, 4, 16}, Ws[3] = {128, 512, 2048};
    for (int it = TP * 4 + wv; it < T * 4; it += nw) {
        const int t = it >> 2, hg = it & 3;
        const bool samp = t >= TP;
        const int sb = samp ? (t - TP) >> 2 : 0, s = samp ? (t - TP) & 3 : 0, tp = t & (SEQ - 1);
        float o[3], lse[3];
#pragma unroll
        for (int g = 0; g < 3; ++g) {
            const int hd = g * 4 + hg, d = dil[g], W = Ws[g];
            sq[lane] = bf2f(QKV[(size_t)t * QKVD + hd * 64 + lane]) * 0.125f;
            const float* cache = p.in[5 + g];
            float sc[3];
#pragma unroll
            for (int r = 0; r < 3; ++r) {
                const int jj = r * 64 + lane;
                float v = -INFINITY;
                if (jj <= 128) {
                    if (!samp) {
                        const int kt = tp - jj * d;
                        if (kt >= 0) {
                            const bf16_t* kp = QKV + (size_t)(t - jj * d) * QKVD + 768 + hd * 64;
                            float a = 0.f;
#pragma unroll
                            for (int i = 0; i < 8; ++i) { float f[8]; unpack8(*(const uint4*)(kp + 8 * i), f);
#pragma unroll
                                for (int e = 0; e < 8; ++e) a += f[e] * sq[8 * i + e]; }
                            v = a;
                        }
                    } else {
                        const int idx = W + s - jj * d;
                        float a = 0.f;
                        if (idx >= W) {
                            const bf16_t* kp = QKV + (size_t)(TP + sb * 4 + (idx - W)) * QKVD + 768 + hd * 64;
#pragma unroll
                            for (int i = 0; i < 8; ++i) { float f[8]; unpack8(*(const uint4*)(kp + 8 * i), f);
#pragma unroll
                                for (int e = 0; e < 8; ++e) a += f[e] * sq[8 * i + e]; }
                        } else {
                            const float4* kp = (const float4*)(cache + (((size_t)sb * W + idx) * 2) * 256 + hg * 64);
#pragma unroll
                            for (int i = 0; i < 16; ++i) { const float4 f = kp[i]; a += f.x * sq[4 * i] + f.y * sq[4 * i + 1] + f.z * sq[4 * i + 2] + f.w * sq[4 * i + 3]; }
                        }
                        v = a;
                    }
                }
                sc[r] = v;
            }
            const float mx = wave_max(fmaxf(sc[0], fmaxf(sc[1], sc[2])));
            float ps = 0.f;
#pragma unroll
            for (int r = 0; r < 3; ++r) { const float e = (sc[r] == -INFINITY) ? 0.f : __expf(sc[r] - mx); sp[r * 64 + lane] = e; ps += e; }
            const float den = wave_sum(ps);
            lse[g] = mx + __logf(den);
            float a = 0.f;
            const int nj = samp ? 129 : min(129, tp / d + 1);
            if (!samp) {
                const bf16_t* vp = QKV + (size_t)t * QKVD + 1536 + hd * 64 + lane;
#pragma unroll 4
                for (int jj = 0; jj < nj; ++jj) a += sp[jj] * bf2f(vp[-(ptrdiff_t)jj * d * QKVD]);
            } else {
                for (int jj = 0; jj < nj; ++jj) {
                    const int idx = W + s - jj * d;
                    const float vv = idx >= W ? bf2f(QKV[(size_t)(TP + sb * 4 + (idx - W)) * QKVD + 1536 + hd * 64 + lane]) : cache[(((size_t)sb * W + idx) * 2 + 1) * 256 + hg * 64 + lane];
                    a += sp[jj] * vv;
                }
            }
            o[g] = a / den;
        }
        const float ml = fmaxf(lse[0], fmaxf(lse[1], lse[2]));
        const float e0 = __expf(lse[0] - ml), e1 = __expf(lse[1] - ml), e2 = __expf(lse[2] - ml), rs = 1.f / (e0 + e1 + e2);
        AO[(size_t)t * ATTD + (0 * 4 + hg) * 64 + lane] = f2bf(o[0] * e0 * rs);
        AO[(size_t)t * ATTD + (1 * 4 + hg) * 64 + lane] = f2bf(o[1] * e1 * rs);
        AO[(size_t)t * ATTD + (2 * 4 + hg) * 64 + lane] = f2bf(o[2] * e2 * rs);
    }
}


constexpr int VST = 264;
__device__ void att_prompt_phase(const Params& p) {
    const bf16_t* QKV = (const bf16_t*)(p.ws + B_R4);
    bf16_t* AO = (bf16_t*)(p.ws + B_R3);
    float* LSE = (float*)(p.ws + B_DT);
    const int tid = tidx(), lane = tid & 63, wave = tid >> 6, l31 = lane & 31, lh = lane >> 5;
    bf16_t* sK = (bf16_t*)smem;
    bf16_t* sVt = sK + 256 * GST;
    for (int item = bidx(); item < 2 * 12 * 64; item += gridDim.x) {
        const int b = item / 768, hd = (item / 64) % 12, blk = item & 63, g = hd >> 2;
        const int d = (g == 0) ? 1 : (g == 1 ? 4 : 16), nbr = (SEQ / d) / 128, r = blk / nbr, u0 = (blk % nbr) * 128;
        const size_t tb = (size_t)b * SEQ + r;
        __syncthreads();
        for (int idx = tid; idx < 256 * 8; idx += 256) {
            const int kj = idx >> 3, c8 = (idx & 7) * 8, u = u0 - 128 + kj;
            u32x4 kv = {0u, 0u, 0u, 0u}, vv = {0u, 0u, 0u, 0u};
            if (u >= 0) { const bf16_t* src = QKV + (tb + (size_t)u * d) * QKVD + 768 + hd * 64 + c8; kv = *(const u32x4*)src; vv = *(const u32x4*)(src + 768); }
            *(u32x4*)(sK + kj * GST + c8) = kv;
#pragma unroll
            for (int e = 0; e < 4; ++e) { sVt[(c8 + 2 * e) * VST + kj] = (bf16_t)(vv[e] & 0xffffu); sVt[(c8 + 2 * e + 1) * VST + kj] = (bf16_t)(vv[e] >> 16); }
        }
        const int qi = 32 * wave + l31;
        const size_t tq = tb + (size_t)(u0 + qi) * d;
        bf16x8 qf[4];
#pragma unroll
        for (int ks = 0; ks < 4; ++ks) qf[ks] = *(const bf16x8*)(QKV + tq * QKVD + hd * 64 + ks * 16 + 8 * lh);
        __syncthreads();
        f32x16 S[5];
#pragma unroll
        for (int tt = 0; tt < 5; ++tt) {
#pragma unroll
            for (int e = 0; e < 16; ++e) S[tt][e] = 0.f;
#pragma unroll
            for (int ks = 0; ks < 4; ++ks) S[tt] = mfma32(ldsfrag(sK, 32 * (wave + tt) + l31, GST, ks * 16 + 8 * lh), qf[ks], S[tt]);
        }
        float mx = -INFINITY;
#pragma unroll
        for (int tt = 0; tt < 5; ++tt)
#pragma unroll
            for (int e = 0; e < 16; ++e) {
                const int kj = 32 * (wave + tt) + (e & 3) + 8 * (e >> 2) + 4 * lh;
                const bool valid = (kj >= qi) && (kj <= qi + 128) && (u0 - 128 + kj >= 0);
                const float sv = valid ? S[tt][e] * 0.125f : -INFINITY;
                S[tt][e] = sv; mx = fmaxf(mx, sv);
            }
        mx = fmaxf(mx, __shfl_xor(mx, 32));
        float den = 0.f;
#pragma unroll
        for (int tt = 0; tt < 5; ++tt)
#pragma unroll
            for (int e = 0; e < 16; ++e) { const float pe = __expf(S[tt][e] - mx); S[tt][e] = pe; den += pe; }
        den += __shfl_xor(den, 32);
        f32x16 O[2];
#pragma unroll
        for (int i = 0; i < 2; ++i)
#pragma unroll
            for (int e = 0; e < 16; ++e) O[i][e] = 0.f;
#pragma unroll
        for (int tt = 0; tt < 5; ++tt)
#pragma unroll
            for (int s2 = 0; s2 < 2; ++s2) {
                union { bf16x8 v; unsigned u[4]; } pb;
#pragma unroll
                for (int e = 0; e < 4; ++e) pb.u[e] = pack2(S[tt][8 * s2 + 2 * e], S[tt][8 * s2 + 2 * e + 1]);
#pragma unroll
                for (int i = 0; i < 2; ++i) {
                    const bf16_t* vp = sVt + (32 * i + l31) * VST + 32 * (wave + tt) + 16 * s2 + 4 * lh;
                    union { bf16x8 v; uint2 h[2]; } va;
                    va.h[0] = *(const uint2*)vp; va.h[1] = *(const uint2*)(vp + 8);
                    O[i] = mfma32(va.v, pb.v, O[i]);
                }
            }
        const float rden = 1.f / den;
#pragma unroll
        for (int i = 0; i < 2; ++i)
#pragma unroll
            for (int rg = 0; rg < 4; ++rg)
                *(uint2*)(AO + tq * ATTD + hd * 64 + 32 * i + 8 * rg + 4 * lh) = make_uint2(pack2(O[i][4 * rg] * rden, O[i][4 * rg + 1] * rden), pack2(O[i][4 * rg + 2] * rden, O[i][4 * rg + 3] * rden));
        if (lh == 0) LSE[tq * 12 + hd] = mx + __logf(den);
    }
}

__device__ void att_mix_phase(const Params& p) {
    bf16_t* AO = (bf16_t*)(p.ws + B_R3);
    const float* LSE = (const float*)(p.ws + B_DT);
    const int gtid = bidx() * blockDim.x + tidx(), gsz = gridDim.x * blockDim.x;
    for (int it = gtid; it < TP * 32; it += gsz) {
        const int t = it >> 5, hg = (it >> 3) & 3, c8 = (it & 7) * 8;
        const float l0 = LSE[(size_t)t * 12 + hg], l1 = LSE[(size_t)t * 12 + 4 + hg], l2 = LSE[(size_t)t * 12 + 8 + hg];
        const float ml = fmaxf(l0, fmaxf(l1, l2));
        float al[3] = {__expf(l0 - ml), __expf(l1 - ml), __expf(l2 - ml)};
        const float rs = 1.f / (al[0] + al[1] + al[2]);
#pragma unroll
        for (int g = 0; g < 3; ++g) {
            u32x4* ptr = (u32x4*)(AO + (size_t)t * ATTD + (g * 4 + hg) * 64 + c8);
            const u32x4 v = *ptr; const float a = al[g] * rs;
            u32x4 o;
#pragma unroll
            for (int e = 0; e < 4; ++e) o[e] = pack2(__uint_as_float(v[e] << 16) * a, __uint_as_float(v[e] & 0xffff0000u) * a);
            *ptr = o;
        }
    }
}

enum { OP_INIT = 0, OP_NORM, OP_FINAL, OP_SSM_IN, OP_SSM_CONV, OP_SSM_STATE, OP_SSM_SCAN, OP_SSM_OUT, OP_SSM_OG, OP_GLA_IN, OP_GLA_GATE, OP_GLA_STATE, OP_GLA_SCAN,
       OP_GLA_OUT, OP_GLA_OG, OP_ATT_IN, OP_ATT_ROPE, OP_ATT_ATT, OP_ATT_OG, OP_FFN_GU, OP_FFN_DN, OP_ATT_MIX };
__device__ void run_phase(const Params& p, int ph) {
    const bf16_t* Hb = (const bf16_t*)(p.ws + B_HB);
    int op = p.prog[ph][0]; const int a = p.prog[ph][1];
#ifdef ONLY_OP
    if (op != ONLY_OP) return;
    op = ONLY_OP;
#endif
    switch (op) {
        case OP_INIT: convert_weights(p); copy_caches(p); norm_phase(p, 0); break;
        case OP_NORM: norm_phase(p, 1); break;
        case OP_FINAL: norm_phase(p, 2); break;
        case OP_SSM_IN: gemm_phase<EPI_SSM_IN>(p, Hb, (const bf16_t*)(p.ws + W_SSM_IN) + (size_t)a * SSM_INP * D, D, SSM_INP / 128); break;
        case OP_SSM_CONV: ssm_conv_phase(p, a); break;
        case OP_SSM_STATE: ssm_state_phase(p, a); break;
        case OP_SSM_SCAN: ssm_scan_phase(p, a); break;
        case OP_SSM_OUT: ssm_out_phase(p, a); break;
        case OP_SSM_OG: gemm_phase<EPI_RESADD>(p, (const bf16_t*)(p.ws + B_R4), (const bf16_t*)(p.ws + W_SSM_OUT) + (size_t)a * D * DI, DI, 8); break;
        case OP_GLA_IN: gemm_phase<EPI_GLA_IN>(p, Hb, (const bf16_t*)(p.ws + W_GLA_IN), D, GLA_INP / 128); break;
        case OP_GLA_GATE: gla_gate_phase(p); break;
        case OP_GLA_STATE: gla_state_phase(p); break;
        case OP_GLA_SCAN: gla_scan_phase(p); break;
        case OP_GLA_OUT: gla_out_phase(p); break;
        case OP_GLA_OG: gemm_phase<EPI_RESADD>(p, (const bf16_t*)(p.ws + B_R3), (const bf16_t*)(p.ws + W_GLA_OUT), D, 8); break;
        case OP_ATT_IN: gemm_phase<EPI_ATT_IN>(p, Hb, (const bf16_t*)(p.ws + W_ATT_QKV), D, QKVD / 128); break;
        case OP_ATT_ROPE: att_rope_phase(p); break;
        case OP_ATT_ATT: att_prompt_phase(p); __syncthreads(); att_phase(p); break;
        case OP_ATT_MIX: att_mix_phase(p); break;
        case OP_ATT_OG: gemm_phase<EPI_RESADD>(p, (const bf16_t*)(p.ws + B_R3), (const bf16_t*)(p.ws + W_ATT_OUT), ATTD, 8); break;
        case OP_FFN_GU: gemm_phase<EPI_SWIGLU>(p, Hb, (const bf16_t*)(p.ws + W_FFN_GU) + (size_t)a * 2 * DFF * D, D, 2 * DFF / 128); break;
        case OP_FFN_DN: gemm_phase<EPI_RESADD>(p, (const bf16_t*)(p.ws + B_R4), (const bf16_t*)(p.ws + W_FFN_DN) + (size_t)a * D * DFF, DFF, 8); break;
        default: break;
    }
}

#ifndef REPEAT_OP
#define REPEAT_OP -1
#endif
#ifndef REPEAT_N
#define REPEAT_N 1
#endif
__global__ void __launch_bounds__(256, 2) mega(Params p, int ph_lo, int ph_hi, int coop) {
    __shared__ uint4 xb_words;
    if (threadIdx.x == 0) xb_words = make_uint4(0u, 0u, 0u, 0u);
    __syncthreads();
    XcdBarrier xb = xcd_barrier_post((unsigned*)(p.ws + B_BAR), (volatile LAS unsigned*)&xb_words);
    if (coop < 0) cg::this_grid().sync();
    int rep = 0;
    for (int ph = ph_lo; ph < ph_hi;) {
        run_phase(p, ph);
        if (REPEAT_OP >= 0 && p.prog[ph][0] == REPEAT_OP && rep < REPEAT_N) { ++rep; __syncthreads(); continue; }
        rep = 0;
        if (ph + 1 < ph_hi) xcd_barrier(xb);
        ++ph;
    }
}

static void add_wd(Params& p, int& n, int& tiles, const float* src, const float* gain, bf16_t* dst, int K, int N, int Npad, int mode, int gmod = 0) {
    WDesc& d = p.wd[n++]; d.src = src; d.gain = gain; d.dst = dst; d.K = K; d.N = N; d.Npad = Npad; d.mode = mode; d.tile0 = tiles; d.gmod = gmod ? gmod : K;
    tiles += (Npad / 64) * (K / 64);
}

extern "C" void kernel_launch(void* const* d_in, const int* in_sizes, int n_in, void* d_out, int out_size, void* d_ws, size_t ws_size, hipStream_t stream) {
    if (ws_size < B_END) { fprintf(stderr, "workspace too small: %zu < %zu\n", ws_size, (size_t)B_END); return; }
    Params p; memset(&p, 0, sizeof(p));
    for (int i = 0; i < 29; ++i) p.in[i] = (const float*)d_in[i];
    p.out = (float*)d_out; p.ws = (unsigned char*)d_ws;
    unsigned char* ws = p.ws;
    int n = 0, tiles = 0;
    for (int j = 0; j < 2; ++j) {
        const int layer = j * 3;
        add_wd(p, n, tiles, p.in[13] + (size_t)j * D * SSM_IN, p.in[8] + layer * D, (bf16_t*)(ws + W_SSM_IN) + (size_t)j * SSM_INP * D, D, SSM_IN, SSM_INP, 0);
        add_wd(p, n, tiles, p.in[20] + (size_t)j * DI * D, p.in[19] + j * DI, (bf16_t*)(ws + W_SSM_OUT) + (size_t)j * D * DI, DI, D, D, 0);
    }
    add_wd(p, n, tiles, p.in[21], p.in[8] + 1 * D, (bf16_t*)(ws + W_GLA_IN), D, GLA_IN, GLA_INP, 0);
    add_wd(p, n, tiles, p.in[25], p.in[24], (bf16_t*)(ws + W_GLA_OUT), D, D, D, 0, 256);
    add_wd(p, n, tiles, p.in[26], p.in[8] + 2 * D, (bf16_t*)(ws + W_ATT_QKV), D, QKVD, QKVD, 0);
    add_wd(p, n, tiles, p.in[27], nullptr, (bf16_t*)(ws + W_ATT_OUT), ATTD, D, D, 0);
    for (int l = 0; l < 4; ++l) {
        add_wd(p, n, tiles, p.in[10] + (size_t)l * D * DFF, p.in[9] + l * D, (bf16_t*)(ws + W_FFN_GU) + (size_t)l * 2 * DFF * D, D, DFF, DFF, 1);
        add_wd(p, n, tiles, p.in[11] + (size_t)l * D * DFF, p.in[9] + l * D, (bf16_t*)(ws + W_FFN_GU) + (size_t)l * 2 * DFF * D, D, DFF, DFF, 2);
        add_wd(p, n, tiles, p.in[12] + (size_t)l * DFF * D, nullptr, (bf16_t*)(ws + W_FFN_DN) + (size_t)l * D * DFF, DFF, D, D, 0);
    }
    p.wtiles = tiles;
    {
        int np = 0;
        auto add = [&](int op, int a) { p.prog[np][0] = (unsigned char)op; p.prog[np][1] = (unsigned char)a; ++np; };
        add(OP_INIT, 0);
        for (int l = 0; l < 4; ++l) {
            const int m = l % 3, j = l / 3;
            if (m == 0) { add(OP_SSM_IN, j); add(OP_SSM_CONV, j); add(OP_SSM_STATE, j); add(OP_SSM_SCAN, j); add(OP_SSM_OUT, j); add(OP_SSM_OG, j); }
            else if (m == 1) { add(OP_GLA_IN, 0); add(OP_GLA_GATE, 0); add(OP_GLA_STATE, 0); add(OP_GLA_SCAN, 0); add(OP_GLA_OUT, 0); add(OP_GLA_OG, 0); }
            else { add(OP_ATT_IN, 0); add(OP_ATT_ROPE, 0); add(OP_ATT_ATT, 0); add(OP_ATT_MIX, 0); add(OP_ATT_OG, 0); }
            add(OP_NORM, 0); add(OP_FFN_GU, l); add(OP_FFN_DN, l);
            add(l < 3 ? OP_NORM : OP_FINAL, 0);
        }
        p.nphase = np;
    }
    static int grid_blocks = 0;
    if (!grid_blocks) {
        int dev = 0, cus = 0, per_cu = 0;
        hipGetDevice(&dev);
        hipDeviceGetAttribute(&cus, hipDeviceAttributeMultiprocessorCount, dev);
        hipOccupancyMaxActiveBlocksPerMultiprocessor(&per_cu, mega, 256, 0);
        if (per_cu > 2) per_cu = 2;
        if (per_cu < 1) per_cu = 1;
        grid_blocks = cus * per_cu;
    }
#if ONE_LAUNCH
    hipMemsetAsync(p.ws + B_BAR, 0, XCD_BAR_WORDS * 4, stream);
    int lo = 0, hi = p.nphase, coop = 1;
    void* args[] = {&p, &lo, &hi, &coop};
    hipError_t e = hipLaunchCooperativeKernel((void*)mega, dim3(grid_blocks), dim3(256), args, 0, stream);
    if (e != hipSuccess) fprintf(stderr, "cooperative launch failed: %s (grid %d)\n", hipGetErrorString(e), grid_blocks);
#else
    for (int ph = 0; ph < p.nphase; ++ph) mega<<<grid_blocks, 256, 0, stream>>>(p, ph, ph + 1, 0);
#endif
}
```

Baseline: 5.751 ms.

## Use 512-thread blocks with 256x256 GEMM tiles and a hardcoded phase program

```diff
diff --git a/kernel.hip b/kernel.hip
--- a/kernel.hip
+++ b/kernel.hip
@@ -16,8 +16,8 @@
 #define DEVI __device__ __forceinline__
 
 constexpr int D = 1024, TP = 16384, TS = 128, T = TP + TS, SEQ = 8192, DFF = 2816;
-constexpr int SSM_IN = 5152, SSM_INP = 5248, DI = 2048, CONVD = 3072;
-constexpr int GLA_IN = 3088, GLA_INP = 3200;
+constexpr int SSM_IN = 5152, SSM_INP = 5376, DI = 2048, CONVD = 3072;
+constexpr int GLA_IN = 3088, GLA_INP = 3328;
 constexpr int QKVD = 2304, ATTD = 768;
 constexpr float EPS = 1e-6f;
 
@@ -35,22 +35,24 @@
                  B_R6 = B_R5 + (size_t)T * CONVD * 2, B_DT = B_R6 + 67108864ull, B_DTS = B_DT + (size_t)T * 32 * 4, B_ACS = B_DTS + (size_t)T * 32 * 4,
                  B_GLOW = B_ACS + (size_t)T * 32 * 4, B_BAR = al(B_GLOW + (size_t)T * 16 * 4), B_END = B_BAR + 16384;
 
-struct WDesc { const float* src; const float* gain; bf16_t* dst; int K, N, Npad, mode, tile0, gmod, pad; };
-constexpr int NWD = 20;
+struct WDesc { const float* src; const float* gain; bf16_t* dst; int K, N, mode, tile0, gmod; };
 struct Params {
     const float* in[29];
     float* out;
     unsigned char* ws;
-    WDesc wd[NWD];
-    int wtiles, nphase;
-    unsigned char prog[64][2];
+    int nphase, pad0;
 };
 
 constexpr int LDS_BYTES = 79872;
-__shared__ __attribute__((aligned(16))) unsigned char smem[LDS_BYTES];
-
-DEVI int tidx() { int t = threadIdx.x; asm volatile("" : "+v"(t)); return t; }
-DEVI int bidx() { int b = blockIdx.x; asm volatile("" : "+s"(b)); return b; }
+__shared__ __attribute__((aligned(16))) unsigned char smem[2 * LDS_BYTES];
+
+DEVI int rtid() { int t = threadIdx.x; asm volatile("" : "+v"(t)); return t; }
+DEVI int rbid() { int b = blockIdx.x; asm volatile("" : "+s"(b)); return b; }
+DEVI int vhalf() { return __builtin_amdgcn_readfirstlane(rtid() >> 8); }
+DEVI int tidx() { return rtid() & 255; }
+DEVI int bidx() { return rbid() * 2 + vhalf(); }
+#define VGRID ((int)gridDim.x * 2)
+#define VSMEM (smem + vhalf() * LDS_BYTES)
 DEVI unsigned short f2bf(float f) { unsigned u = __float_as_uint(f); u += 0x7fffu + ((u >> 16) & 1u); return (unsigned short)(u >> 16); }
 DEVI float bf2f(unsigned short h) { return __uint_as_float(((unsigned)h) << 16); }
 DEVI unsigned pack2(float a, float b) { return (unsigned)f2bf(a) | ((unsigned)f2bf(b) << 16); }
@@ -132,13 +134,29 @@
     __syncthreads();
 }
 
-__device__ void convert_weights(const Params& p) {
-    float* tile = (float*)smem;
+DEVI void convert_weights(const Params& p) {
+    int z_; asm volatile("s_mov_b32 %0, 0" : "=s"(z_)); unsigned char* ws_ = p.ws + z_; float* out_ = p.out + z_; (void)ws_; (void)out_;
+    float* tile = (float*)VSMEM;
     const int tid = tidx();
-    for (int it = bidx(); it < p.wtiles; it += gridDim.x) {
-        int di = 0;
-        for (int i = 1; i < NWD; ++i) if (it >= p.wd[i].tile0) di = i;
-        const WDesc& d = p.wd[di];
+    constexpr int T_SI = (SSM_INP / 64) * (D / 64), T_SO = (D / 64) * (DI / 64), T_GI = (GLA_INP / 64) * (D / 64), T_GO = (D / 64) * (D / 64),
+                  T_AQ = (QKVD / 64) * (D / 64), T_AO = (D / 64) * (ATTD / 64), T_FF = (DFF / 64) * (D / 64);
+    constexpr int P0 = 2 * (T_SI + T_SO), P1 = P0 + T_GI, P2 = P1 + T_GO, P3 = P2 + T_AQ, P4 = P3 + T_AO, WT = P4 + 12 * T_FF;
+    for (int it = bidx(); it < WT; it += VGRID) {
+        WDesc d; d.gain = nullptr; d.mode = 0; d.gmod = 1 << 30;
+        if (it < P0) {
+            const int j = it / (T_SI + T_SO), r = it - j * (T_SI + T_SO);
+            if (r < T_SI) { d.src = p.in[13] + (size_t)j * D * SSM_IN; d.gain = p.in[8] + j * 3 * D; d.dst = (bf16_t*)(ws_ + W_SSM_IN) + (size_t)j * SSM_INP * D; d.K = D; d.N = SSM_IN; d.tile0 = j * (T_SI + T_SO); }
+            else { d.src = p.in[20] + (size_t)j * DI * D; d.gain = p.in[19] + j * DI; d.dst = (bf16_t*)(ws_ + W_SSM_OUT) + (size_t)j * D * DI; d.K = DI; d.N = D; d.tile0 = j * (T_SI + T_SO) + T_SI; }
+        } else if (it < P1) { d.src = p.in[21]; d.gain = p.in[8] + D; d.dst = (bf16_t*)(ws_ + W_GLA_IN); d.K = D; d.N = GLA_IN; d.tile0 = P0; }
+        else if (it < P2) { d.src = p.in[25]; d.gain = p.in[24]; d.gmod = 256; d.dst = (bf16_t*)(ws_ + W_GLA_OUT); d.K = D; d.N = D; d.tile0 = P1; }
+        else if (it < P3) { d.src = p.in[26]; d.gain = p.in[8] + 2 * D; d.dst = (bf16_t*)(ws_ + W_ATT_QKV); d.K = D; d.N = QKVD; d.tile0 = P2; }
+        else if (it < P4) { d.src = p.in[27]; d.dst = (bf16_t*)(ws_ + W_ATT_OUT); d.K = ATTD; d.N = D; d.tile0 = P3; }
+        else {
+            const int q = (it - P4) / T_FF, l = q / 3, w = q - l * 3;
+            d.tile0 = P4 + q * T_FF;
+            if (w < 2) { d.src = (w == 0 ? p.in[10] : p.in[11]) + (size_t)l * D * DFF; d.gain = p.in[9] + l * D; d.dst = (bf16_t*)(ws_ + W_FFN_GU) + (size_t)l * 2 * DFF * D; d.K = D; d.N = DFF; d.mode = 1 + w; }
+            else { d.src = p.in[12] + (size_t)l * DFF * D; d.dst = (bf16_t*)(ws_ + W_FFN_DN) + (size_t)l * D * DFF; d.K = DFF; d.N = D; }
+        }
         const int lt = it - d.tile0, nkt = d.K / 64, ntile = lt / nkt, ktile = lt % nkt;
         const int n0 = ntile * 64, k0 = ktile * 64;
         __syncthreads();
@@ -146,7 +164,7 @@
             const int nn = tid & 63, n = n0 + nn;
             for (int kk = tid >> 6; kk < 64; kk += 4) {
                 float v = 0.f;
-                if (n < d.N) { v = d.src[(size_t)(k0 + kk) * d.N + n]; if (d.gain) v *= d.gain[(k0 + kk) % d.gmod]; }
+                if (n < d.N) { v = d.src[(size_t)(k0 + kk) * d.N + n]; if (d.gain) v *= d.gain[(k0 + kk) & (d.gmod - 1)]; }
                 tile[kk * 65 + nn] = v;
             }
         }
@@ -154,7 +172,7 @@
         {
             const int r = tid >> 2, seg = tid & 3, n = n0 + r;
             int drow = n;
-            if (d.mode) { const int t = n >> 6, c = n & 63; drow = t * 128 + (c >> 5) * 64 + (d.mode == 2 ? 32 : 0) + (c & 31); }
+            if (d.mode) { const int t = n >> 7, c = n & 127; drow = t * 256 + (c >> 5) * 64 + (d.mode == 2 ? 32 : 0) + (c & 31); }
             unsigned w[8];
 #pragma unroll
             for (int e = 0; e < 8; ++e) w[e] = pack2(tile[(seg * 16 + 2 * e) * 65 + r], tile[(seg * 16 + 2 * e + 1) * 65 + r]);
@@ -164,8 +182,9 @@
     }
 }
 
-__device__ void copy_caches(const Params& p) {
-    const size_t gtid = (size_t)bidx() * blockDim.x + tidx(), gsz = (size_t)gridDim.x * blockDim.x;
+DEVI void copy_caches(const Params& p) {
+    int z_; asm volatile("s_mov_b32 %0, 0" : "=s"(z_)); unsigned char* ws_ = p.ws + z_; float* out_ = p.out + z_; (void)ws_; (void)out_;
+    const size_t gtid = (size_t)bidx() * 256 + tidx(), gsz = (size_t)VGRID * 256;
     const int Ws[3] = {128, 512, 2048};
     const size_t oo[3] = {O_KV0S, O_KV1S, O_KV2S};
 #pragma unroll
@@ -173,7 +192,7 @@
         const int W = Ws[g];
         const size_t per = (size_t)(W - 4) * 128, tot = 32 * per;
         const float4* src = (const float4*)p.in[5 + g];
-        float4* dst = (float4*)(p.out + oo[g]);
+        float4* dst = (float4*)(out_ + oo[g]);
         for (size_t i = gtid; i < tot; i += gsz) {
             const size_t sb = i / per, rem = i % per;
             dst[sb * W * 128 + rem] = src[(sb * W + 4) * 128 + rem];
@@ -181,10 +200,11 @@
     }
 }
 
-__device__ void norm_phase(const Params& p, int mode) {
-    const int lane = tidx() & 63, wv = (bidx() * blockDim.x + tidx()) >> 6, nw = (gridDim.x * blockDim.x) >> 6;
-    float* X = p.out;
-    bf16_t* Hb = (bf16_t*)(p.ws + B_HB);
+DEVI void norm_phase(const Params& p, int mode) {
+    int z_; asm volatile("s_mov_b32 %0, 0" : "=s"(z_)); unsigned char* ws_ = p.ws + z_; float* out_ = p.out + z_; (void)ws_; (void)out_;
+    const int lane = tidx() & 63, wv = (bidx() * 256 + tidx()) >> 6, nw = (VGRID * 256) >> 6;
+    float* X = out_;
+    bf16_t* Hb = (bf16_t*)(ws_ + B_HB);
     for (int r = wv; r < T; r += nw) {
         const float* src = mode == 0 ? (r < TP ? p.in[0] + (size_t)r * D : p.in[1] + (size_t)(r - TP) * D) : X + (size_t)r * D;
         float4 v[4]; float ss = 0.f;
@@ -208,91 +228,122 @@
 
 enum { EPI_SSM_IN = 0, EPI_GLA_IN = 1, EPI_ATT_IN = 2, EPI_RESADD = 3, EPI_SWIGLU = 4 };
 constexpr int GST = 72;
-
-template <int EPI>
-__device__ void gemm_phase(const Params& p, const bf16_t* __restrict__ A, const bf16_t* __restrict__ Bt, int K, int nN) {
-    const int tid = tidx(), lane = tid & 63, wave = tid >> 6, wm = wave >> 1, wn = wave & 1, l31 = lane & 31, lh = lane >> 5;
-    bf16_t* sA = (bf16_t*)smem; bf16_t* sB = sA + 128 * GST;
-    const int nM = T / 128, ntiles = nM * nN, nk = K / 64;
-    for (int tile = bidx(); tile < ntiles; tile += gridDim.x) {
-        const int mt = tile / nN, nt = tile % nN;
-        const bf16_t* Ag = A + (size_t)mt * 128 * K; const bf16_t* Bg = Bt + (size_t)nt * 128 * K;
-        f32x16 acc[2][2];
-#pragma unroll
-        for (int i = 0; i < 2; ++i)
+constexpr int GBUF = 2 * 128 * GST;
+
+template <int EPI, int K>
+DEVI void gemm_phase(const Params& p, const bf16_t* __restrict__ A, const bf16_t* __restrict__ Bt, int nN) {
+    int z_; asm volatile("s_mov_b32 %0, 0" : "=s"(z_)); unsigned char* ws_ = p.ws + z_; float* out_ = p.out + z_; (void)ws_; (void)out_;
+    const int tid = rtid(), lane = tid & 63, wave = tid >> 6, wm = wave >> 2, wn = wave & 3, l31 = lane & 31, lh = lane >> 5;
+    constexpr int SBUF = 2 * 256 * GST;
+    bf16_t* const s0 = (bf16_t*)smem;
+    constexpr int nkfull = K / 64, KCH = 4;
+    const int nMt = (EPI == EPI_RESADD) ? 64 : 65;
+    const int nfull = nMt * nN, nch = (EPI == EPI_RESADD) ? (nkfull + KCH - 1) / KCH : 0, nunits = nfull + nch * nN;
+    const int bid = rbid(), xcd = bid & 7, lb = bid >> 3, nper = (int)gridDim.x >> 3;
+    for (int rnd = 0; rnd * (int)gridDim.x < nunits; ++rnd) {
+        const int u = (rnd * 8 + xcd) * nper + lb;
+        if (u >= nunits) continue;
+        int mt, nt, kt0, kt1; bool atomic = false;
+        if (u < nfull) {
+            const int per_group = 8 * nN, gm = u / per_group, rem = u - gm * per_group, fm = gm * 8, gsz = (nMt - fm) < 8 ? (nMt - fm) : 8;
+            mt = fm + rem % gsz; nt = rem / gsz; kt0 = 0; kt1 = nkfull;
+        } else {
+            const int v = u - nfull, ch = v / nN; mt = 64; nt = v - ch * nN; kt0 = ch * KCH; kt1 = (kt0 + KCH < nkfull) ? kt0 + KCH : nkfull; atomic = true;
+        }
+        const int nk = kt1 - kt0;
+        const char* Ab = (const char*)A + (size_t)kt0 * 128; const char* Bb = (const char*)(Bt + (size_t)nt * 256 * K) + (size_t)kt0 * 128;
+        unsigned aoff[4];
+#pragma unroll
+        for (int i = 0; i < 4; ++i) { int gr = mt * 256 + (tid >> 3) + 64 * i; gr = gr < T ? gr : T - 1; aoff[i] = (unsigned)gr * (unsigned)(K * 2) + (unsigned)((tid & 7) * 16); }
+        const unsigned boff = (unsigned)(tid >> 3) * (unsigned)(K * 2) + (unsigned)((tid & 7) * 16);
+        const unsigned lso = (unsigned)((tid >> 3) * GST + (tid & 7) * 8);
+        f32x16 acc[4][2];
+#pragma unroll
+        for (int i = 0; i < 4; ++i)
 #pragma unroll
             for (int j = 0; j < 2; ++j)
 #pragma unroll
                 for (int e = 0; e < 16; ++e) acc[i][j][e] = 0.f;
         u32x4 ra[4], rb[4];
-#pragma unroll
-        for (int i = 0; i < 4; ++i) { const int v = tid + 256 * i, row = v >> 3, cv = v & 7; ra[i] = *(const u32x4*)(Ag + (size_t)row * K + cv * 8); rb[i] = *(const u32x4*)(Bg + (size_t)row * K + cv * 8); }
+#define G_LOAD(KT) { const int kk_ = (KT) < nk ? (KT) : nk - 1; const char* ab_ = Ab + (size_t)kk_ * 128; const char* bb_ = Bb + (size_t)kk_ * 128; \
+            _Pragma("unroll") for (int i = 0; i < 4; ++i) ra[i] = *(const u32x4*)(ab_ + aoff[i]); \
+            _Pragma("unroll") for (int i = 0; i < 4; ++i) rb[i] = *(const u32x4*)(bb_ + (size_t)i * 128 * K + boff); }
+#define G_STORE(BUF) { bf16_t* sa_ = s0 + (BUF) * SBUF; bf16_t* sb_ = sa_ + 256 * GST; \
+            _Pragma("unroll") for (int i = 0; i < 4; ++i) *(u32x4*)(sa_ + lso + i * 64 * GST) = ra[i]; \
+            _Pragma("unroll") for (int i = 0; i < 4; ++i) *(u32x4*)(sb_ + lso + i * 64 * GST) = rb[i]; }
+        __syncthreads();
+        G_LOAD(0); G_STORE(0); G_LOAD(1);
+        __syncthreads();
         for (int kt = 0; kt < nk; ++kt) {
+            if (kt + 1 < nk) G_STORE((kt + 1) & 1);
+            G_LOAD(kt + 2);
+            const bf16_t* cA = s0 + (kt & 1) * SBUF; const bf16_t* cB = cA + 256 * GST;
+#pragma unroll
+            for (int ks = 0; ks < 4; ++ks) {
+                bf16x8 a[4], b[2];
+#pragma unroll
+                for (int i = 0; i < 4; ++i) a[i] = ldsfrag(cA, 128 * wm + 32 * i + l31, GST, ks * 16 + 8 * lh);
+#pragma unroll
+                for (int j = 0; j < 2; ++j) b[j] = ldsfrag(cB, 64 * wn + 32 * j + l31, GST, ks * 16 + 8 * lh);
+#pragma unroll
+                for (int i = 0; i < 4; ++i)
+#pragma unroll
+                    for (int j = 0; j < 2; ++j) acc[i][j] = mfma32(b[j], a[i], acc[i][j]);
+            }
             __syncthreads();
-#pragma unroll
-            for (int i = 0; i < 4; ++i) { const int v = tid + 256 * i, row = v >> 3, cv = v & 7; *(u32x4*)(sA + row * GST + cv * 8) = ra[i]; *(u32x4*)(sB + row * GST + cv * 8) = rb[i]; }
-            __syncthreads();
-            const int kn = (kt + 1 < nk) ? kt + 1 : kt;
-#pragma unroll
-            for (int i = 0; i < 4; ++i) { const int v = tid + 256 * i, row = v >> 3, cv = v & 7; ra[i] = *(const u32x4*)(Ag + (size_t)row * K + kn * 64 + cv * 8); rb[i] = *(const u32x4*)(Bg + (size_t)row * K + kn * 64 + cv * 8); }
-#pragma unroll
-            for (int ks = 0; ks < 4; ++ks) {
-                bf16x8 a[2], b[2];
-#pragma unroll
-                for (int i = 0; i < 2; ++i) { a[i] = ldsfrag(sA, 64 * wm + 32 * i + l31, GST, ks * 16 + 8 * lh); b[i] = ldsfrag(sB, 64 * wn + 32 * i + l31, GST, ks * 16 + 8 * lh); }
-#pragma unroll
-                for (int i = 0; i < 2; ++i)
-#pragma unroll
-                    for (int j = 0; j < 2; ++j) acc[i][j] = mfma32(b[j], a[i], acc[i][j]);
-            }
-        }
-#pragma unroll
-        for (int i = 0; i < 2; ++i) {
-            const int row = mt * 128 + 64 * wm + 32 * i + l31;
-            if (EPI == EPI_SWIGLU) {
-                bf16_t* H = (bf16_t*)(p.ws + B_R4);
-#pragma unroll
-                for (int rg = 0; rg < 4; ++rg) {
-                    const int hc = nt * 64 + wn * 32 + 8 * rg + 4 * lh;
-                    float o[4];
-#pragma unroll
-                    for (int e = 0; e < 4; ++e) o[e] = silu_f(acc[i][0][4 * rg + e]) * acc[i][1][4 * rg + e];
-                    *(uint2*)(H + (size_t)row * DFF + hc) = make_uint2(pack2(o[0], o[1]), pack2(o[2], o[3]));
-                }
-            } else {
-#pragma unroll
-                for (int j = 0; j < 2; ++j)
+        }
+#pragma unroll
+        for (int i = 0; i < 4; ++i) {
+            const int row = mt * 256 + 128 * wm + 32 * i + l31;
+            if (row < T) {
+                if (EPI == EPI_SWIGLU) {
+                    bf16_t* H = (bf16_t*)(ws_ + B_R4);
 #pragma unroll
                     for (int rg = 0; rg < 4; ++rg) {
-                        const int col = nt * 128 + 64 * wn + 32 * j + 8 * rg + 4 * lh;
-                        const float v0 = acc[i][j][4 * rg], v1 = acc[i][j][4 * rg + 1], v2 = acc[i][j][4 * rg + 2], v3 = acc[i][j][4 * rg + 3];
-                        if (EPI == EPI_RESADD) {
-                            float4* xp = (float4*)(p.out + (size_t)row * D + col);
-                            float4 x = *xp; x.x += v0; x.y += v1; x.z += v2; x.w += v3; *xp = x;
-                        } else if (EPI == EPI_SSM_IN) {
-                            const uint2 pk = make_uint2(pack2(v0, v1), pack2(v2, v3));
-                            if (col < DI) *(uint2*)((bf16_t*)(p.ws + B_R3) + (size_t)row * DI + col) = pk;
-                            else if (col < DI + CONVD) *(uint2*)((bf16_t*)(p.ws + B_R4) + (size_t)row * CONVD + (col - DI)) = pk;
-                            else if (col < SSM_IN) *(float4*)((float*)(p.ws + B_DT) + (size_t)row * 32 + (col - DI - CONVD)) = make_float4(v0, v1, v2, v3);
-                        } else if (EPI == EPI_GLA_IN) {
-                            if (col < 3072) *(uint2*)((bf16_t*)(p.ws + B_R4) + (size_t)row * 3072 + col) = make_uint2(pack2(v0, v1), pack2(v2, v3));
-                            else if (col < GLA_IN) *(float4*)((float*)(p.ws + B_GLOW) + (size_t)row * 16 + (col - 3072)) = make_float4(v0, v1, v2, v3);
-                        } else {
-                            *(uint2*)((bf16_t*)(p.ws + B_R4) + (size_t)row * QKVD + col) = make_uint2(pack2(v0, v1), pack2(v2, v3));
+                        const int hc = nt * 128 + wn * 32 + 8 * rg + 4 * lh;
+                        float o[4];
+#pragma unroll
+                        for (int e = 0; e < 4; ++e) o[e] = silu_f(acc[i][0][4 * rg + e]) * acc[i][1][4 * rg + e];
+                        *(uint2*)(H + (size_t)row * DFF + hc) = make_uint2(pack2(o[0], o[1]), pack2(o[2], o[3]));
+                    }
+                } else {
+#pragma unroll
+                    for (int j = 0; j < 2; ++j)
+#pragma unroll
+                        for (int rg = 0; rg < 4; ++rg) {
+                            const int col = nt * 256 + 64 * wn + 32 * j + 8 * rg + 4 * lh;
+                            const float v0 = acc[i][j][4 * rg], v1 = acc[i][j][4 * rg + 1], v2 = acc[i][j][4 * rg + 2], v3 = acc[i][j][4 * rg + 3];
+                            if (EPI == EPI_RESADD) {
+                                float* xf = out_ + (size_t)row * D + col;
+                                if (atomic) { unsafeAtomicAdd(xf, v0); unsafeAtomicAdd(xf + 1, v1); unsafeAtomicAdd(xf + 2, v2); unsafeAtomicAdd(xf + 3, v3); }
+                                else { float4 x = *(float4*)xf; x.x += v0; x.y += v1; x.z += v2; x.w += v3; *(float4*)xf = x; }
+                            } else if (EPI == EPI_SSM_IN) {
+                                const uint2 pk = make_uint2(pack2(v0, v1), pack2(v2, v3));
+                                if (col < DI) *(uint2*)((bf16_t*)(ws_ + B_R3) + (size_t)row * DI + col) = pk;
+                                else if (col < DI + CONVD) *(uint2*)((bf16_t*)(ws_ + B_R4) + (size_t)row * CONVD + (col - DI)) = pk;
+                                else if (col < SSM_IN) *(float4*)((float*)(ws_ + B_DT) + (size_t)row * 32 + (col - DI - CONVD)) = make_float4(v0, v1, v2, v3);
+                            } else if (EPI == EPI_GLA_IN) {
+                                if (col < 3072) *(uint2*)((bf16_t*)(ws_ + B_R4) + (size_t)row * 3072 + col) = make_uint2(pack2(v0, v1), pack2(v2, v3));
+                                else if (col < GLA_IN) *(float4*)((float*)(ws_ + B_GLOW) + (size_t)row * 16 + (col - 3072)) = make_float4(v0, v1, v2, v3);
+                            } else {
+                                *(uint2*)((bf16_t*)(ws_ + B_R4) + (size_t)row * QKVD + col) = make_uint2(pack2(v0, v1), pack2(v2, v3));
+                            }
                         }
-                    }
-            }
-        }
-    }
-}
-
-__device__ void ssm_conv_phase(const Params& p, int j) {
-    const bf16_t* raw = (const bf16_t*)(p.ws + B_R4);
-    bf16_t* act = (bf16_t*)(p.ws + B_R5);
+                }
+            }
+        }
+    }
+    __syncthreads();
+}
+
+DEVI void ssm_conv_phase(const Params& p, int j) {
+    int z_; asm volatile("s_mov_b32 %0, 0" : "=s"(z_)); unsigned char* ws_ = p.ws + z_; float* out_ = p.out + z_; (void)ws_; (void)out_;
+    const bf16_t* raw = (const bf16_t*)(ws_ + B_R4);
+    bf16_t* act = (bf16_t*)(ws_ + B_R5);
     const float* cw = p.in[14] + (size_t)j * 4 * CONVD; const float* cb = p.in[15] + (size_t)j * CONVD;
     const float* sbuf = p.in[3] + (size_t)j * 32 * 3 * CONVD;
-    float* convp = p.out + O_CONVP + (size_t)j * 2 * 3 * CONVD; float* convs = p.out + O_CONVS + (size_t)j * 32 * 3 * CONVD;
-    const size_t gtid = (size_t)bidx() * blockDim.x + tidx(), gsz = (size_t)gridDim.x * blockDim.x;
+    float* convp = out_ + O_CONVP + (size_t)j * 2 * 3 * CONVD; float* convs = out_ + O_CONVS + (size_t)j * 32 * 3 * CONVD;
+    const size_t gtid = (size_t)bidx() * 256 + tidx(), gsz = (size_t)VGRID * 256;
     const size_t tot = (size_t)T * (CONVD / 8);
     for (size_t it = gtid; it < tot; it += gsz) {
         const int t = (int)(it / (CONVD / 8)), c8 = (int)(it % (CONVD / 8)) * 8;
@@ -331,31 +382,43 @@
             for (int e = 0; e < 8; ++e) o[e] = xr[0][e];
         }
     }
-    const float* DT = (const float*)(p.ws + B_DT); float* DTS = (float*)(p.ws + B_DTS); float* ACS = (float*)(p.ws + B_ACS);
+    const float* DT = (const float*)(ws_ + B_DT); float* DTS = (float*)(ws_ + B_DTS); float* ACS = (float*)(ws_ + B_ACS);
     const float* dtb = p.in[16] + j * 32; const float* alog = p.in[17] + j * 32;
-    for (size_t it = gtid; it < 128 * 32 + TS * 32; it += gsz) {
-        if (it < 128 * 32) {
-            const int c = (int)(it >> 5), h = (int)(it & 31);
-            const float Ah = -__expf(alog[h]), bh = dtb[h]; float run = 0.f;
-            for (int q = 0; q < 128; ++q) { const size_t o = (size_t)(c * 128 + q) * 32 + h; const float d = softplus_f(DT[o] + bh); DTS[o] = d; run += Ah * d; ACS[o] = run; }
-        } else {
-            const int r = (int)(it - 128 * 32), h = r & 31; const size_t o = (size_t)(TP + (r >> 5)) * 32 + h;
-            const float d = softplus_f(DT[o] + dtb[h]); DTS[o] = d; ACS[o] = -__expf(alog[h]) * d;
-        }
+    {
+        const int lane = tidx() & 63, wv = (bidx() * 256 + tidx()) >> 6, nw = VGRID * 4;
+        for (int it = wv; it < 128 * 32; it += nw) {
+            const int c = it >> 5, h = it & 31;
+            const float Ah = -__expf(alog[h]), bh = dtb[h];
+            float carry = 0.f;
+#pragma unroll
+            for (int ps = 0; ps < 2; ++ps) {
+                const size_t o = (size_t)(c * 128 + ps * 64 + lane) * 32 + h;
+                const float d = softplus_f(DT[o] + bh); DTS[o] = d;
+                float a = Ah * d;
+#pragma unroll
+                for (int off = 1; off < 64; off <<= 1) { const float t = __shfl_up(a, off); if (lane >= off) a += t; }
+                a += carry; ACS[o] = a; carry = __shfl(a, 63);
+            }
+        }
+    }
+    for (size_t it = gtid; it < TS * 32; it += gsz) {
+        const int r = (int)it, h = r & 31; const size_t o = (size_t)(TP + (r >> 5)) * 32 + h;
+        const float d = softplus_f(DT[o] + dtb[h]); DTS[o] = d; ACS[o] = -__expf(alog[h]) * d;
     }
 }
 
 constexpr int SST = 136;
-__device__ void ssm_state_phase(const Params& p, int j) {
-    const bf16_t* act = (const bf16_t*)(p.ws + B_R5);
-    const float* DTS = (const float*)(p.ws + B_DTS); const float* ACS = (const float*)(p.ws + B_ACS);
-    bf16_t* ST = (bf16_t*)(p.ws + B_R6);
+DEVI void ssm_state_phase(const Params& p, int j) {
+    int z_; asm volatile("s_mov_b32 %0, 0" : "=s"(z_)); unsigned char* ws_ = p.ws + z_; float* out_ = p.out + z_; (void)ws_; (void)out_;
+    const bf16_t* act = (const bf16_t*)(ws_ + B_R5);
+    const float* DTS = (const float*)(ws_ + B_DTS); const float* ACS = (const float*)(ws_ + B_ACS);
+    bf16_t* ST = (bf16_t*)(ws_ + B_R6);
     const int tid = tidx(), lane = tid & 63, wave = tid >> 6, l31 = lane & 31, lh = lane >> 5;
-    bf16_t* sBt = (bf16_t*)smem;
+    bf16_t* sBt = (bf16_t*)VSMEM;
     bf16_t* sXt = sBt + 128 * SST;
     float* sw = (float*)(sXt + 64 * SST);
     const int nprompt = 128 * 4, nitems = nprompt + 32 * 4;
-    for (int item = bidx(); item < nitems; item += gridDim.x) {
+    for (int item = bidx(); item < nitems; item += VGRID) {
         if (item < nprompt) {
             const int c = item >> 2, g = item & 3, t0 = c * 128;
             __syncthreads();
@@ -400,10 +463,10 @@
             }
         } else {
             const int sb = (item - nprompt) >> 2, g = (item - nprompt) & 3, pp = tid >> 2, nq = tid & 3;
-            const float* st_in = p.in[2] + (size_t)j * 32 * 262144; float* st_out = p.out + O_SSMS + (size_t)j * 32 * 262144;
-            const bf16_t* Z = (const bf16_t*)(p.ws + B_R3); bf16_t* Y = (bf16_t*)(p.ws + B_R4);
+            const float* st_in = p.in[2] + (size_t)j * 32 * 262144; float* st_out = out_ + O_SSMS + (size_t)j * 32 * 262144;
+            const bf16_t* Z = (const bf16_t*)(ws_ + B_R3); bf16_t* Y = (bf16_t*)(ws_ + B_R4);
             const float* dsk = p.in[18] + j * 32;
-            float* red = (float*)smem;
+            float* red = (float*)VSMEM;
             float ssq[4] = {0.f, 0.f, 0.f, 0.f};
             __syncthreads();
             for (int hh = 0; hh < 8; ++hh) {
@@ -458,11 +521,12 @@
     }
 }
 
-__device__ void ssm_scan_phase(const Params& p, int j) {
-    bf16_t* ST = (bf16_t*)(p.ws + B_R6);
-    const float* ACS = (const float*)(p.ws + B_ACS);
-    float* outp = p.out + O_SSMP + (size_t)j * 2 * 262144;
-    const int gtid = bidx() * blockDim.x + tidx(), gsz = gridDim.x * blockDim.x;
+DEVI void ssm_scan_phase(const Params& p, int j) {
+    int z_; asm volatile("s_mov_b32 %0, 0" : "=s"(z_)); unsigned char* ws_ = p.ws + z_; float* out_ = p.out + z_; (void)ws_; (void)out_;
+    bf16_t* ST = (bf16_t*)(ws_ + B_R6);
+    const float* ACS = (const float*)(ws_ + B_ACS);
+    float* outp = out_ + O_SSMP + (size_t)j * 2 * 262144;
+    const int gtid = bidx() * 256 + tidx(), gsz = VGRID * 256;
     for (int it = gtid; it < 2 * 32 * 2048; it += gsz) {
         const int b = it >> 16, h = (it >> 11) & 31, e4 = (it & 2047) * 4;
         float s0 = 0.f, s1 = 0.f, s2 = 0.f, s3 = 0.f;
@@ -479,18 +543,19 @@
     }
 }
 
-__device__ void ssm_out_phase(const Params& p, int j) {
-    const bf16_t* act = (const bf16_t*)(p.ws + B_R5);
-    const float* DTS = (const float*)(p.ws + B_DTS); const float* ACS = (const float*)(p.ws + B_ACS);
-    const bf16_t* ST = (const bf16_t*)(p.ws + B_R6); const bf16_t* Z = (const bf16_t*)(p.ws + B_R3);
-    bf16_t* Y = (bf16_t*)(p.ws + B_R4);
+DEVI void ssm_out_phase(const Params& p, int j) {
+    int z_; asm volatile("s_mov_b32 %0, 0" : "=s"(z_)); unsigned char* ws_ = p.ws + z_; float* out_ = p.out + z_; (void)ws_; (void)out_;
+    const bf16_t* act = (const bf16_t*)(ws_ + B_R5);
+    const float* DTS = (const float*)(ws_ + B_DTS); const float* ACS = (const float*)(ws_ + B_ACS);
+    const bf16_t* ST = (const bf16_t*)(ws_ + B_R6); const bf16_t* Z = (const bf16_t*)(ws_ + B_R3);
+    bf16_t* Y = (bf16_t*)(ws_ + B_R4);
     const float* dsk = p.in[18] + j * 32;
     const int tid = tidx(), lane = tid & 63, wave = tid >> 6, l31 = lane & 31, lh = lane >> 5;
-    bf16_t* RA = (bf16_t*)smem;
+    bf16_t* RA = (bf16_t*)VSMEM;
     bf16_t* RB = RA + 128 * SST;
     float* sacs = (float*)(RB + 128 * SST);
     float* sdts = sacs + 1024;
-    for (int item = bidx(); item < 512; item += gridDim.x) {
+    for (int item = bidx(); item < 512; item += VGRID) {
         const int c = item >> 2, g = item & 3, t0 = c * 128;
         __syncthreads();
         for (int idx = tid; idx < 128 * 16; idx += 256) {
@@ -587,12 +652,13 @@
 }
 
 constexpr int GCH = 64;
-__device__ void gla_gate_phase(const Params& p) {
-    const float* GLOW = (const float*)(p.ws + B_GLOW); float* BC = (float*)(p.ws + B_HB);
+DEVI void gla_gate_phase(const Params& p) {
+    int z_; asm volatile("s_mov_b32 %0, 0" : "=s"(z_)); unsigned char* ws_ = p.ws + z_; float* out_ = p.out + z_; (void)ws_; (void)out_;
+    const float* GLOW = (const float*)(ws_ + B_GLOW); float* BC = (float*)(ws_ + B_HB);
     const float* wg = p.in[22]; const float* gb = p.in[23];
     const int tid = tidx();
     const int nitems = TP / GCH + 32;
-    for (int item = bidx(); item < nitems; item += gridDim.x) {
+    for (int item = bidx(); item < nitems; item += VGRID) {
         int t0, len;
         if (item < TP / GCH) { t0 = item * GCH; len = GCH; } else { t0 = TP + (item - TP / GCH) * 4; len = 4; }
         float w0[16], w1[16];
@@ -612,15 +678,16 @@
 }
 
 constexpr int QST = 72;
-__device__ void gla_state_phase(const Params& p) {
-    const bf16_t* QK = (const bf16_t*)(p.ws + B_R4);
-    const float* BC = (const float*)(p.ws + B_HB);
-    bf16_t* U = (bf16_t*)(p.ws + B_R6);
+DEVI void gla_state_phase(const Params& p) {
+    int z_; asm volatile("s_mov_b32 %0, 0" : "=s"(z_)); unsigned char* ws_ = p.ws + z_; float* out_ = p.out + z_; (void)ws_; (void)out_;
+    const bf16_t* QK = (const bf16_t*)(ws_ + B_R4);
+    const float* BC = (const float*)(ws_ + B_HB);
+    bf16_t* U = (bf16_t*)(ws_ + B_R6);
     const int tid = tidx(), lane = tid & 63, wave = tid >> 6, l31 = lane & 31, lh = lane >> 5;
-    bf16_t* sVt = (bf16_t*)smem;
+    bf16_t* sVt = (bf16_t*)VSMEM;
     bf16_t* sKt = sVt + 256 * QST;
     const int nprompt = (TP / GCH) * 4, nitems = nprompt + 128;
-    for (int item = bidx(); item < nitems; item += gridDim.x) {
+    for (int item = bidx(); item < nitems; item += VGRID) {
         __syncthreads();
         if (item < nprompt) {
             const int c = item >> 2, h = item & 3, t0 = c * GCH;
@@ -669,9 +736,9 @@
                     }
         } else {
             const int sb = (item - nprompt) >> 2, h = (item - nprompt) & 3, v = tid;
-            const float* s_in = p.in[4] + ((size_t)sb * 4 + h) * 32768; float* s_out = p.out + O_GLAS + ((size_t)sb * 4 + h) * 32768;
-            bf16_t* OG = (bf16_t*)(p.ws + B_R3);
-            float* sq = (float*)smem; float* sk = sq + 128; float* sa = sk + 128; float* red = sa + 128;
+            const float* s_in = p.in[4] + ((size_t)sb * 4 + h) * 32768; float* s_out = out_ + O_GLAS + ((size_t)sb * 4 + h) * 32768;
+            bf16_t* OG = (bf16_t*)(ws_ + B_R3);
+            float* sq = (float*)VSMEM; float* sk = sq + 128; float* sa = sk + 128; float* red = sa + 128;
             float S[128];
 #pragma unroll
             for (int k = 0; k < 128; ++k) S[k] = s_in[(size_t)k * 256 + v];
@@ -702,11 +769,12 @@
     }
 }
 
-__device__ void gla_scan_phase(const Params& p) {
-    bf16_t* U = (bf16_t*)(p.ws + B_R6);
-    const float* BC = (const float*)(p.ws + B_HB);
-    float* outp = p.out + O_GLAP;
-    const int gtid = bidx() * blockDim.x + tidx(), gsz = gridDim.x * blockDim.x;
+DEVI void gla_scan_phase(const Params& p) {
+    int z_; asm volatile("s_mov_b32 %0, 0" : "=s"(z_)); unsigned char* ws_ = p.ws + z_; float* out_ = p.out + z_; (void)ws_; (void)out_;
+    bf16_t* U = (bf16_t*)(ws_ + B_R6);
+    const float* BC = (const float*)(ws_ + B_HB);
+    float* outp = out_ + O_GLAP;
+    const int gtid = bidx() * 256 + tidx(), gsz = VGRID * 256;
     for (int it = gtid; it < 2 * 4 * 8192; it += gsz) {
         const int b = it >> 15, h = (it >> 13) & 3, v = (it >> 5) & 255, k4 = (it & 31) * 4;
         float s0 = 0.f, s1 = 0.f, s2 = 0.f, s3 = 0.f;
@@ -724,18 +792,19 @@
     }
 }
 
-__device__ void gla_out_phase(const Params& p) {
-    const bf16_t* QK = (const bf16_t*)(p.ws + B_R4);
-    const float* BC = (const float*)(p.ws + B_HB);
-    const bf16_t* U = (const bf16_t*)(p.ws + B_R6);
-    bf16_t* OG = (bf16_t*)(p.ws + B_R3);
+DEVI void gla_out_phase(const Params& p) {
+    int z_; asm volatile("s_mov_b32 %0, 0" : "=s"(z_)); unsigned char* ws_ = p.ws + z_; float* out_ = p.out + z_; (void)ws_; (void)out_;
+    const bf16_t* QK = (const bf16_t*)(ws_ + B_R4);
+    const float* BC = (const float*)(ws_ + B_HB);
+    const bf16_t* U = (const bf16_t*)(ws_ + B_R6);
+    bf16_t* OG = (bf16_t*)(ws_ + B_R3);
     const int tid = tidx(), lane = tid & 63, wave = tid >> 6, l31 = lane & 31, lh = lane >> 5;
-    bf16_t* sQ = (bf16_t*)smem;
+    bf16_t* sQ = (bf16_t*)VSMEM;
     bf16_t* sK = sQ + 64 * SST;
     bf16_t* sVt = sK + 64 * SST;
     float* sred = (float*)(sVt + 256 * QST);
     const int nitems = (TP / GCH) * 4;
-    for (int item = bidx(); item < nitems; item += gridDim.x) {
+    for (int item = bidx(); item < nitems; item += VGRID) {
         const int c = item >> 2, h = item & 3, t0 = c * GCH;
         __syncthreads();
         for (int idx = tid; idx < GCH * 16; idx += 256) {
@@ -845,9 +914,10 @@
     }
 }
 
-__device__ void att_rope_phase(const Params& p) {
-    bf16_t* QKV = (bf16_t*)(p.ws + B_R4);
-    const int gtid = bidx() * blockDim.x + tidx(), gsz = gridDim.x * blockDim.x;
+DEVI void att_rope_phase(const Params& p) {
+    int z_; asm volatile("s_mov_b32 %0, 0" : "=s"(z_)); unsigned char* ws_ = p.ws + z_; float* out_ = p.out + z_; (void)ws_; (void)out_;
+    bf16_t* QKV = (bf16_t*)(ws_ + B_R4);
+    const int gtid = bidx() * 256 + tidx(), gsz = VGRID * 256;
     const int Ws[3] = {128, 512, 2048};
     const size_t op[3] = {O_KV0P, O_KV1P, O_KV2P}, os[3] = {O_KV0S, O_KV1S, O_KV2S};
     for (int it = gtid; it < T * 12; it += gsz) {
@@ -883,8 +953,8 @@
         }
         const int W = Ws[g];
         float* dst = nullptr;
-        if (!samp) { const int b = t >> 13, tp = t & (SEQ - 1); if (tp >= SEQ - W) dst = p.out + op[g] + (((size_t)b * W + (tp - (SEQ - W))) * 2) * 256 + hg * 64; }
-        else { const int sb = (t - TP) >> 2, s = (t - TP) & 3; dst = p.out + os[g] + (((size_t)sb * W + (W - 4 + s)) * 2) * 256 + hg * 64; }
+        if (!samp) { const int b = t >> 13, tp = t & (SEQ - 1); if (tp >= SEQ - W) dst = out_ + op[g] + (((size_t)b * W + (tp - (SEQ - W))) * 2) * 256 + hg * 64; }
+        else { const int sb = (t - TP) >> 2, s = (t - TP) & 3; dst = out_ + os[g] + (((size_t)sb * W + (W - 4 + s)) * 2) * 256 + hg * 64; }
         if (dst) {
 #pragma unroll
             for (int i = 0; i < 16; ++i) ((float4*)dst)[i] = make_float4(kf[4 * i], kf[4 * i + 1], kf[4 * i + 2], kf[4 * i + 3]);
@@ -894,12 +964,13 @@
     }
 }
 
-__device__ void att_phase(const Params& p) {
-    const bf16_t* QKV = (const bf16_t*)(p.ws + B_R4);
-    bf16_t* AO = (bf16_t*)(p.ws + B_R3);
+DEVI void att_phase(const Params& p) {
+    int z_; asm volatile("s_mov_b32 %0, 0" : "=s"(z_)); unsigned char* ws_ = p.ws + z_; float* out_ = p.out + z_; (void)ws_; (void)out_;
+    const bf16_t* QKV = (const bf16_t*)(ws_ + B_R4);
+    bf16_t* AO = (bf16_t*)(ws_ + B_R3);
     const int lane = tidx() & 63, wib = tidx() >> 6;
-    const int wv = (bidx() * blockDim.x + tidx()) >> 6, nw = (gridDim.x * blockDim.x) >> 6;
-    float* sq = (float*)smem + wib * 256;
+    const int wv = (bidx() * 256 + tidx()) >> 6, nw = (VGRID * 256) >> 6;
+    float* sq = (float*)VSMEM + wib * 256;
     float* sp = sq + 64;
     const int dil[3] = {1, 4, 16}, Ws[3] = {128, 512, 2048};
     for (int it = TP * 4 + wv; it < T * 4; it += nw) {
@@ -979,14 +1050,15 @@
 
 
 constexpr int VST = 264;
-__device__ void att_prompt_phase(const Params& p) {
-    const bf16_t* QKV = (const bf16_t*)(p.ws + B_R4);
-    bf16_t* AO = (bf16_t*)(p.ws + B_R3);
-    float* LSE = (float*)(p.ws + B_DT);
+DEVI void att_prompt_phase(const Params& p) {
+    int z_; asm volatile("s_mov_b32 %0, 0" : "=s"(z_)); unsigned char* ws_ = p.ws + z_; float* out_ = p.out + z_; (void)ws_; (void)out_;
+    const bf16_t* QKV = (const bf16_t*)(ws_ + B_R4);
+    bf16_t* AO = (bf16_t*)(ws_ + B_R3);
+    float* LSE = (float*)(ws_ + B_DT);
     const int tid = tidx(), lane = tid & 63, wave = tid >> 6, l31 = lane & 31, lh = lane >> 5;
-    bf16_t* sK = (bf16_t*)smem;
+    bf16_t* sK = (bf16_t*)VSMEM;
     bf16_t* sVt = sK + 256 * GST;
-    for (int item = bidx(); item < 2 * 12 * 64; item += gridDim.x) {
+    for (int item = bidx(); item < 2 * 12 * 64; item += VGRID) {
         const int b = item / 768, hd = (item / 64) % 12, blk = item & 63, g = hd >> 2;
         const int d = (g == 0) ? 1 : (g == 1 ? 4 : 16), nbr = (SEQ / d) / 128, r = blk / nbr, u0 = (blk % nbr) * 128;
         const size_t tb = (size_t)b * SEQ + r;
@@ -1060,10 +1132,11 @@
     }
 }
 
-__device__ void att_mix_phase(const Params& p) {
-    bf16_t* AO = (bf16_t*)(p.ws + B_R3);
-    const float* LSE = (const float*)(p.ws + B_DT);
-    const int gtid = bidx() * blockDim.x + tidx(), gsz = gridDim.x * blockDim.x;
+DEVI void att_mix_phase(const Params& p) {
+    int z_; asm volatile("s_mov_b32 %0, 0" : "=s"(z_)); unsigned char* ws_ = p.ws + z_; float* out_ = p.out + z_; (void)ws_; (void)out_;
+    bf16_t* AO = (bf16_t*)(ws_ + B_R3);
+    const float* LSE = (const float*)(ws_ + B_DT);
+    const int gtid = bidx() * 256 + tidx(), gsz = VGRID * 256;
     for (int it = gtid; it < TP * 32; it += gsz) {
         const int t = it >> 5, hg = (it >> 3) & 3, c8 = (it & 7) * 8;
         const float l0 = LSE[(size_t)t * 12 + hg], l1 = LSE[(size_t)t * 12 + 4 + hg], l2 = LSE[(size_t)t * 12 + 8 + hg];
@@ -1083,10 +1156,21 @@
 }
 
 enum { OP_INIT = 0, OP_NORM, OP_FINAL, OP_SSM_IN, OP_SSM_CONV, OP_SSM_STATE, OP_SSM_SCAN, OP_SSM_OUT, OP_SSM_OG, OP_GLA_IN, OP_GLA_GATE, OP_GLA_STATE, OP_GLA_SCAN,
-       OP_GLA_OUT, OP_GLA_OG, OP_ATT_IN, OP_ATT_ROPE, OP_ATT_ATT, OP_ATT_OG, OP_FFN_GU, OP_FFN_DN, OP_ATT_MIX };
-__device__ void run_phase(const Params& p, int ph) {
+       OP_GLA_OUT, OP_GLA_OG, OP_ATT_IN_, OP_ATT_ROPE, OP_ATT_ATT, OP_ATT_MIX, OP_ATT_OG, OP_FFN_GU, OP_FFN_DN };
+constexpr int OP_ATT_IN = OP_ATT_IN_;
+DEVI int phase_op(int ph, int& a) {
+    int l, q, op; a = 0;
+    if (ph == 0) return OP_INIT;
+    if (ph <= 10) { l = 0; q = ph - 1; } else if (ph <= 20) { l = 1; q = ph - 11; } else if (ph <= 29) { l = 2; q = ph - 21; } else { l = 3; q = ph - 30; }
+    const int nmix = (l == 2) ? 5 : 6;
+    if (q < nmix) { op = (l == 1 ? OP_GLA_IN : (l == 2 ? OP_ATT_IN_ : OP_SSM_IN)) + q; a = l / 3; }
+    else { const int k = q - nmix; op = (k == 0) ? OP_NORM : (k == 1 ? OP_FFN_GU : (k == 2 ? OP_FFN_DN : (l == 3 ? OP_FINAL : OP_NORM))); a = l; }
+    return op;
+}
+DEVI int phase_op_only(int ph) { int a; return phase_op(ph, a); }
+DEVI void run_phase(const Params& p, int ph) {
     const bf16_t* Hb = (const bf16_t*)(p.ws + B_HB);
-    int op = p.prog[ph][0]; const int a = p.prog[ph][1];
+    int a = 0; int op = phase_op(ph, a);
 #ifdef ONLY_OP
     if (op != ONLY_OP) return;
     op = ONLY_OP;
@@ -1095,25 +1179,25 @@
         case OP_INIT: convert_weights(p); copy_caches(p); norm_phase(p, 0); break;
         case OP_NORM: norm_phase(p, 1); break;
         case OP_FINAL: norm_phase(p, 2); break;
-        case OP_SSM_IN: gemm_phase<EPI_SSM_IN>(p, Hb, (const bf16_t*)(p.ws + W_SSM_IN) + (size_t)a * SSM_INP * D, D, SSM_INP / 128); break;
+        case OP_SSM_IN: gemm_phase<EPI_SSM_IN, D>(p, Hb, (const bf16_t*)(p.ws + W_SSM_IN) + (size_t)a * SSM_INP * D, SSM_INP / 256); break;
         case OP_SSM_CONV: ssm_conv_phase(p, a); break;
         case OP_SSM_STATE: ssm_state_phase(p, a); break;
         case OP_SSM_SCAN: ssm_scan_phase(p, a); break;
         case OP_SSM_OUT: ssm_out_phase(p, a); break;
-        case OP_SSM_OG: gemm_phase<EPI_RESADD>(p, (const bf16_t*)(p.ws + B_R4), (const bf16_t*)(p.ws + W_SSM_OUT) + (size_t)a * D * DI, DI, 8); break;
-        case OP_GLA_IN: gemm_phase<EPI_GLA_IN>(p, Hb, (const bf16_t*)(p.ws + W_GLA_IN), D, GLA_INP / 128); break;
+        case OP_SSM_OG: gemm_phase<EPI_RESADD, DI>(p, (const bf16_t*)(p.ws + B_R4), (const bf16_t*)(p.ws + W_SSM_OUT) + (size_t)a * D * DI, 4); break;
+        case OP_GLA_IN: gemm_phase<EPI_GLA_IN, D>(p, Hb, (const bf16_t*)(p.ws + W_GLA_IN), GLA_INP / 256); break;
         case OP_GLA_GATE: gla_gate_phase(p); break;
         case OP_GLA_STATE: gla_state_phase(p); break;
         case OP_GLA_SCAN: gla_scan_phase(p); break;
         case OP_GLA_OUT: gla_out_phase(p); break;
-        case OP_GLA_OG: gemm_phase<EPI_RESADD>(p, (const bf16_t*)(p.ws + B_R3), (const bf16_t*)(p.ws + W_GLA_OUT), D, 8); break;
-        case OP_ATT_IN: gemm_phase<EPI_ATT_IN>(p, Hb, (const bf16_t*)(p.ws + W_ATT_QKV), D, QKVD / 128); break;
+        case OP_GLA_OG: gemm_phase<EPI_RESADD, D>(p, (const bf16_t*)(p.ws + B_R3), (const bf16_t*)(p.ws + W_GLA_OUT), 4); break;
+        case OP_ATT_IN: gemm_phase<EPI_ATT_IN, D>(p, Hb, (const bf16_t*)(p.ws + W_ATT_QKV), QKVD / 256); break;
         case OP_ATT_ROPE: att_rope_phase(p); break;
         case OP_ATT_ATT: att_prompt_phase(p); __syncthreads(); att_phase(p); break;
         case OP_ATT_MIX: att_mix_phase(p); break;
-        case OP_ATT_OG: gemm_phase<EPI_RESADD>(p, (const bf16_t*)(p.ws + B_R3), (const bf16_t*)(p.ws + W_ATT_OUT), ATTD, 8); break;
-        case OP_FFN_GU: gemm_phase<EPI_SWIGLU>(p, Hb, (const bf16_t*)(p.ws + W_FFN_GU) + (size_t)a * 2 * DFF * D, D, 2 * DFF / 128); break;
-        case OP_FFN_DN: gemm_phase<EPI_RESADD>(p, (const bf16_t*)(p.ws + B_R4), (const bf16_t*)(p.ws + W_FFN_DN) + (size_t)a * D * DFF, DFF, 8); break;
+        case OP_ATT_OG: gemm_phase<EPI_RESADD, ATTD>(p, (const bf16_t*)(p.ws + B_R3), (const bf16_t*)(p.ws + W_ATT_OUT), 4); break;
+        case OP_FFN_GU: gemm_phase<EPI_SWIGLU, D>(p, Hb, (const bf16_t*)(p.ws + W_FFN_GU) + (size_t)a * 2 * DFF * D, 2 * DFF / 256); break;
+        case OP_FFN_DN: gemm_phase<EPI_RESADD, DFF>(p, (const bf16_t*)(p.ws + B_R4), (const bf16_t*)(p.ws + W_FFN_DN) + (size_t)a * D * DFF, 4); break;
         default: break;
     }
 }
@@ -1124,7 +1208,7 @@
 #ifndef REPEAT_N
 #define REPEAT_N 1
 #endif
-__global__ void __launch_bounds__(256, 2) mega(Params p, int ph_lo, int ph_hi, int coop) {
+__global__ void __launch_bounds__(512, 2) mega(Params p, int ph_lo, int ph_hi, int coop) {
     __shared__ uint4 xb_words;
     if (threadIdx.x == 0) xb_words = make_uint4(0u, 0u, 0u, 0u);
     __syncthreads();
@@ -1133,16 +1217,11 @@
     int rep = 0;
     for (int ph = ph_lo; ph < ph_hi;) {
         run_phase(p, ph);
-        if (REPEAT_OP >= 0 && p.prog[ph][0] == REPEAT_OP && rep < REPEAT_N) { ++rep; __syncthreads(); continue; }
+        if (REPEAT_OP >= 0 && phase_op_only(ph) == REPEAT_OP && rep < REPEAT_N) { ++rep; __syncthreads(); continue; }
         rep = 0;
         if (ph + 1 < ph_hi) xcd_barrier(xb);
         ++ph;
     }
-}
-
-static void add_wd(Params& p, int& n, int& tiles, const float* src, const float* gain, bf16_t* dst, int K, int N, int Npad, int mode, int gmod = 0) {
-    WDesc& d = p.wd[n++]; d.src = src; d.gain = gain; d.dst = dst; d.K = K; d.N = N; d.Npad = Npad; d.mode = mode; d.tile0 = tiles; d.gmod = gmod ? gmod : K;
-    tiles += (Npad / 64) * (K / 64);
 }
 
 extern "C" void kernel_launch(void* const* d_in, const int* in_sizes, int n_in, void* d_out, int out_size, void* d_ws, size_t ws_size, hipStream_t stream) {
@@ -1150,44 +1229,14 @@
     Params p; memset(&p, 0, sizeof(p));
     for (int i = 0; i < 29; ++i) p.in[i] = (const float*)d_in[i];
     p.out = (float*)d_out; p.ws = (unsigned char*)d_ws;
-    unsigned char* ws = p.ws;
-    int n = 0, tiles = 0;
-    for (int j = 0; j < 2; ++j) {
-        const int layer = j * 3;
-        add_wd(p, n, tiles, p.in[13] + (size_t)j * D * SSM_IN, p.in[8] + layer * D, (bf16_t*)(ws + W_SSM_IN) + (size_t)j * SSM_INP * D, D, SSM_IN, SSM_INP, 0);
-        add_wd(p, n, tiles, p.in[20] + (size_t)j * DI * D, p.in[19] + j * DI, (bf16_t*)(ws + W_SSM_OUT) + (size_t)j * D * DI, DI, D, D, 0);
-    }
-    add_wd(p, n, tiles, p.in[21], p.in[8] + 1 * D, (bf16_t*)(ws + W_GLA_IN), D, GLA_IN, GLA_INP, 0);
-    add_wd(p, n, tiles, p.in[25], p.in[24], (bf16_t*)(ws + W_GLA_OUT), D, D, D, 0, 256);
-    add_wd(p, n, tiles, p.in[26], p.in[8] + 2 * D, (bf16_t*)(ws + W_ATT_QKV), D, QKVD, QKVD, 0);
-    add_wd(p, n, tiles, p.in[27], nullptr, (bf16_t*)(ws + W_ATT_OUT), ATTD, D, D, 0);
-    for (int l = 0; l < 4; ++l) {
-        add_wd(p, n, tiles, p.in[10] + (size_t)l * D * DFF, p.in[9] + l * D, (bf16_t*)(ws + W_FFN_GU) + (size_t)l * 2 * DFF * D, D, DFF, DFF, 1);
-        add_wd(p, n, tiles, p.in[11] + (size_t)l * D * DFF, p.in[9] + l * D, (bf16_t*)(ws + W_FFN_GU) + (size_t)l * 2 * DFF * D, D, DFF, DFF, 2);
-        add_wd(p, n, tiles, p.in[12] + (size_t)l * DFF * D, nullptr, (bf16_t*)(ws + W_FFN_DN) + (size_t)l * D * DFF, DFF, D, D, 0);
-    }
-    p.wtiles = tiles;
-    {
-        int np = 0;
-        auto add = [&](int op, int a) { p.prog[np][0] = (unsigned char)op; p.prog[np][1] = (unsigned char)a; ++np; };
-        add(OP_INIT, 0);
-        for (int l = 0; l < 4; ++l) {
-            const int m = l % 3, j = l / 3;
-            if (m == 0) { add(OP_SSM_IN, j); add(OP_SSM_CONV, j); add(OP_SSM_STATE, j); add(OP_SSM_SCAN, j); add(OP_SSM_OUT, j); add(OP_SSM_OG, j); }
-            else if (m == 1) { add(OP_GLA_IN, 0); add(OP_GLA_GATE, 0); add(OP_GLA_STATE, 0); add(OP_GLA_SCAN, 0); add(OP_GLA_OUT, 0); add(OP_GLA_OG, 0); }
-            else { add(OP_ATT_IN, 0); add(OP_ATT_ROPE, 0); add(OP_ATT_ATT, 0); add(OP_ATT_MIX, 0); add(OP_ATT_OG, 0); }
-            add(OP_NORM, 0); add(OP_FFN_GU, l); add(OP_FFN_DN, l);
-            add(l < 3 ? OP_NORM : OP_FINAL, 0);
-        }
-        p.nphase = np;
-    }
+    p.nphase = 40;
     static int grid_blocks = 0;
     if (!grid_blocks) {
         int dev = 0, cus = 0, per_cu = 0;
         hipGetDevice(&dev);
         hipDeviceGetAttribute(&cus, hipDeviceAttributeMultiprocessorCount, dev);
-        hipOccupancyMaxActiveBlocksPerMultiprocessor(&per_cu, mega, 256, 0);
-        if (per_cu > 2) per_cu = 2;
+        hipOccupancyMaxActiveBlocksPerMultiprocessor(&per_cu, mega, 512, 0);
+        if (per_cu > 1) per_cu = 1;
         if (per_cu < 1) per_cu = 1;
         grid_blocks = cus * per_cu;
     }
@@ -1195,9 +1244,9 @@
     hipMemsetAsync(p.ws + B_BAR, 0, XCD_BAR_WORDS * 4, stream);
     int lo = 0, hi = p.nphase, coop = 1;
     void* args[] = {&p, &lo, &hi, &coop};
-    hipError_t e = hipLaunchCooperativeKernel((void*)mega, dim3(grid_blocks), dim3(256), args, 0, stream);
+    hipError_t e = hipLaunchCooperativeKernel((void*)mega, dim3(grid_blocks), dim3(512), args, 0, stream);
     if (e != hipSuccess) fprintf(stderr, "cooperative launch failed: %s (grid %d)\n", hipGetErrorString(e), grid_blocks);
 #else
-    for (int ph = 0; ph < p.nphase; ++ph) mega<<<grid_blocks, 256, 0, stream>>>(p, ph, ph + 1, 0);
+    for (int ph = 0; ph < p.nphase; ++ph) mega<<<grid_blocks, 512, 0, stream>>>(p, ph, ph + 1, 0);
 #endif
 }
```

New measurement: 5.241 ms. 1.1x faster.
